# Optimization experiments

Hardware: AMD Instinct MI355X
Metric: run time of the kernel (lower is better)

Reference implementation:

```python
"""Hybrid parallel-head-group decoder (HGRN2 | gated DeltaNet | Mamba-2 SSD | retention), one inference step over DEPTH layers.

Each layer: h = h + W_out[l] @ concat_g( gate_g * mixer_g(RMSNorm(h)) ), where all four head groups read columns of ONE
combined input projection W_in[l]. A final RMSNorm follows the last layer. 16 learned meta tokens are prepended to every
prompt sequence (positions 0..15) and dropped from y_prompt; sample sequences already hold them in their recurrent state.

Inputs:
  x_prompt       (BATCH, SEQ, D_MODEL)
  x_sample       (DEC_BATCH, DEC_SEQ, D_MODEL)      tokens at positions PAST_LEN .. PAST_LEN+DEC_SEQ-1
  state_hgrn     (DEPTH, DEC_BATCH, HG_HEADS, HEAD_DIM, HEAD_DIM)   HGRN2 state S (forget/key dim, value dim)
  state_gdn      (DEPTH, DEC_BATCH, GDN_HEADS, HEAD_DIM, HEAD_DIM)  gated-delta state S (key dim, value dim)
  state_gdn_conv (DEPTH, DEC_BATCH, CONV_W-1, GDN_CONV_DIM)         last CONV_W-1 pre-conv q/k/v rows
  state_ssd      (DEPTH, DEC_BATCH, SSD_HEADS, SSD_STATE, HEAD_DIM) SSD state h (state dim, head dim)
  state_ssd_conv (DEPTH, DEC_BATCH, CONV_W-1, SSD_CONV_DIM)         last CONV_W-1 pre-conv x/B/C rows
  state_ret      (DEPTH, DEC_BATCH, RET_HEADS, HEAD_DIM, HEAD_DIM)  retention state (key dim, value dim)
  followed by the weights (per-layer arrays stacked on a leading DEPTH axis).
Returns the tuple
  (y_prompt (BATCH, SEQ, D_MODEL), y_sample (DEC_BATCH, DEC_SEQ, D_MODEL),
   new_hgrn_p, new_gdn_p, new_gdn_conv_p, new_ssd_p, new_ssd_conv_p, new_ret_p,   shapes as the state inputs with BATCH
   new_hgrn_s, new_gdn_s, new_gdn_conv_s, new_ssd_s, new_ssd_conv_s, new_ret_s)   shapes as the state inputs (DEC_BATCH)
"""
import math
import jax, jax.numpy as jnp
from jax import lax
import numpy as np

D_MODEL = 1024
BATCH = 8
SEQ = 2048
DEPTH = 4
DEC_BATCH = 128
DEC_SEQ = 1
PAST_LEN = 16384

N_MIXERS = 4
MIX_W = D_MODEL
GROUP_W = MIX_W // N_MIXERS
HEAD_DIM = 64
HG_HEADS = GROUP_W // HEAD_DIM
GDN_HEADS = GROUP_W // HEAD_DIM
SSD_HEADS = GROUP_W // HEAD_DIM
RET_HEADS = GROUP_W // HEAD_DIM
SSD_GROUPS = 2
SSD_STATE = 128
CONV_W = 4
GDN_CONV_DIM = 3 * GROUP_W
SSD_CONV_DIM = GROUP_W + 2 * SSD_GROUPS * SSD_STATE
N_META = 16
CHUNK = 64
ROPE_BASE = 10000.0
EPS = 1e-6
TINY = 1e-30
DT_MIN = 1e-3
DT_MAX = 1e-1
QK_SCALE = HEAD_DIM ** -0.5
IN_SIZES = (GROUP_W, GROUP_W, GROUP_W, GROUP_W,
            GDN_CONV_DIM, GROUP_W, GDN_HEADS, GDN_HEADS,
            SSD_CONV_DIM, GROUP_W, SSD_HEADS,
            GROUP_W, GROUP_W, GROUP_W, GROUP_W)
IN_DIM = sum(IN_SIZES)
F32 = jnp.float32


def group_rms_norm(x, w, groups):
    b, t, width = x.shape
    xg = x.astype(F32).reshape(b, t, groups, width // groups)
    xg = xg * lax.rsqrt(jnp.mean(xg * xg, axis=-1, keepdims=True) + EPS)
    return xg.reshape(b, t, width) * w


def rms_norm(x, w):
    return group_rms_norm(x, w, 1)


def group_norm(x, w, bias, groups):
    b, t, width = x.shape
    xg = x.astype(F32).reshape(b, t, groups, width // groups)
    mu = jnp.mean(xg, axis=-1, keepdims=True)
    xc = xg - mu
    xg = xc * lax.rsqrt(jnp.mean(xc * xc, axis=-1, keepdims=True) + EPS)
    return xg.reshape(b, t, width) * w + bias


def l2_normalize(x):
    return x * lax.rsqrt(jnp.sum(x * x, axis=-1, keepdims=True) + EPS)


def to_heads(x, n):
    b, t, w = x.shape
    return x.reshape(b, t, n, w // n).transpose(0, 2, 1, 3)


def from_heads(o):
    b, h, t, d = o.shape
    return o.transpose(0, 2, 1, 3).reshape(b, t, h * d)


def to_chunks(a):
    b, h, t = a.shape[:3]
    return jnp.moveaxis(a.reshape(b, h, t // CHUNK, CHUNK, *a.shape[3:]), 2, 0)


def from_chunks(o):
    o = jnp.moveaxis(o, 0, 2)
    return o.reshape(o.shape[0], o.shape[1], -1, o.shape[-1])


def masked_exp(diff, mask):
    return jnp.where(mask, jnp.exp(jnp.where(mask, diff, 0.0)), 0.0)


def causal_conv(u, ctx, w, b=None):
    full = jnp.concatenate([ctx.astype(u.dtype), u], axis=1)
    y = lax.conv_general_dilated(full, w[:, None, :].astype(u.dtype), window_strides=(1,), padding='VALID',
                                 dimension_numbers=('NWC', 'WIO', 'NWC'), feature_group_count=u.shape[-1])
    if b is not None:
        y = y + b
    return y, full[:, full.shape[1] - (CONV_W - 1):]


def rotary(x, pos):
    half = x.shape[-1] // 2
    inv_freq = 1.0 / (ROPE_BASE ** jnp.linspace(0.0, 1.0, half, dtype=F32))
    ang = pos[:, None] * inv_freq[None, :]
    cos, sin = jnp.cos(ang), jnp.sin(ang)
    x1, x2 = x[..., :half], x[..., half:]
    return jnp.concatenate([x1 * cos - x2 * sin, x2 * cos + x1 * sin], axis=-1)


def chunk_scalar_decay(S, xs):
    q, k, v, g = xs
    c = g.shape[-1]
    G = jnp.cumsum(g, axis=-1)
    causal = jnp.tril(jnp.ones((c, c), bool))
    decay = masked_exp(G[..., :, None] - G[..., None, :], causal)
    scores = jnp.einsum('bhik,bhjk->bhij', q, k) * decay
    o = (jnp.einsum('bhij,bhjv->bhiv', scores, v)
         + jnp.einsum('bhik,bhkv->bhiv', q * jnp.exp(G)[..., None], S))
    g_last = G[..., -1:]
    S_new = (jnp.exp(g_last)[..., None] * S
             + jnp.einsum('bhjk,bhjv->bhkv', k * jnp.exp(g_last - G)[..., None], v))
    return S_new, o


def step_scalar_decay(S, xs):
    q, k, v, g = xs
    S = jnp.exp(g)[..., None, None] * S + k[..., :, None] * v[..., None, :]
    return S, jnp.einsum('bhk,bhkv->bhv', q, S)


def chunk_vector_decay(S, xs):
    q, k, v, g = xs
    c = g.shape[2]
    G = jnp.cumsum(g, axis=2)
    causal = jnp.tril(jnp.ones((c, c), bool))
    diff = G[:, :, :, None, :] - G[:, :, None, :, :]
    decay = masked_exp(diff, causal[:, :, None])
    scores = jnp.einsum('bhik,bhjk,bhijk->bhij', q, k, decay)
    o = (jnp.einsum('bhij,bhjv->bhiv', scores, v)
         + jnp.einsum('bhik,bhkv->bhiv', q * jnp.exp(G), S))
    g_last = G[:, :, -1]
    S_new = (jnp.exp(g_last)[..., None] * S
             + jnp.einsum('bhjk,bhjv->bhkv', k * jnp.exp(g_last[:, :, None] - G), v))
    return S_new, o


def step_vector_decay(S, xs):
    q, k, v, g = xs
    S = jnp.exp(g)[..., None] * S + k[..., :, None] * v[..., None, :]
    return S, jnp.einsum('bhk,bhkv->bhv', q, S)


def chunk_gated_delta(S, xs):
    q, k, v, g, beta = xs
    c = g.shape[-1]
    G = jnp.cumsum(g, axis=-1)
    causal = jnp.tril(jnp.ones((c, c), bool))
    strict = jnp.tril(jnp.ones((c, c), bool), -1)
    decay = masked_exp(G[..., :, None] - G[..., None, :], causal)
    m = jnp.where(strict, jnp.einsum('bhik,bhjk->bhij', k, k) * decay * beta[..., :, None], 0.0)
    lhs = jnp.eye(c, dtype=m.dtype) + m
    rhs = jnp.concatenate([v * beta[..., None], k * (beta * jnp.exp(G))[..., None]], axis=-1)
    sol = lax.linalg.triangular_solve(lhs, rhs, left_side=True, lower=True, unit_diagonal=True)
    dv = v.shape[-1]
    u = sol[..., :dv] - jnp.einsum('bhik,bhkv->bhiv', sol[..., dv:], S)
    qk = jnp.einsum('bhik,bhjk->bhij', q, k) * decay
    o = (jnp.einsum('bhik,bhkv->bhiv', q * jnp.exp(G)[..., None], S)
         + jnp.einsum('bhij,bhjv->bhiv', qk, u))
    g_last = G[..., -1:]
    S_new = (jnp.exp(g_last)[..., None] * S
             + jnp.einsum('bhjk,bhjv->bhkv', k * jnp.exp(g_last - G)[..., None], u))
    return S_new, o


def step_gated_delta(S, xs):
    q, k, v, g, beta = xs
    S = jnp.exp(g)[..., None, None] * S
    u = beta[..., None] * (v - jnp.einsum('bhk,bhkv->bhv', k, S))
    S = S + k[..., :, None] * u[..., None, :]
    return S, jnp.einsum('bhk,bhkv->bhv', q, S)


def run_mixer(chunk_fn, step_fn, args, S0, prompt):
    if prompt:
        S, o_meta = chunk_fn(S0, tuple(a[:, :, :N_META] for a in args))
        S, o = lax.scan(chunk_fn, S, tuple(to_chunks(a[:, :, N_META:]) for a in args))
        return S, jnp.concatenate([o_meta, from_chunks(o)], axis=2)
    S, o = lax.scan(step_fn, S0, tuple(jnp.moveaxis(a, 2, 0) for a in args))
    return S, jnp.moveaxis(o, 0, 2)


def mixer(hn, pos, w_in_l, lb, hgrn_norm_w_l, gdn_conv_w_l, gdn_a_log_l, gdn_dt_bias_l, gdn_norm_w_l,
          ssd_conv_w_l, ssd_conv_b_l, ssd_a_log_l, ssd_dt_bias_l, ssd_d_l, ssd_norm_w_l,
          ret_norm_w_l, ret_norm_b_l, w_out_l,
          s_hgrn, s_gdn, gdn_ctx, s_ssd, ssd_ctx, s_ret, prompt):
    bsz, t, _ = hn.shape
    proj = jnp.einsum('btd,de->bte', hn, w_in_l)
    offsets = [int(o) for o in np.cumsum(IN_SIZES)[:-1]]
    (a_q, a_f, a_i, a_z, b_qkv, b_z, b_a, b_b, c_xbc, c_z, c_dt,
     d_q, d_k, d_v, d_z) = jnp.split(proj, offsets, axis=-1)

    a_k = (1.0 - lb) * jax.nn.sigmoid(-a_f)
    log_f = jnp.log(jnp.maximum(lb + (1.0 - lb) * jax.nn.sigmoid(a_f), TINY))
    s_hgrn, o_a = run_mixer(chunk_vector_decay, step_vector_decay,
                            (to_heads(jax.nn.silu(a_q), HG_HEADS) * QK_SCALE, to_heads(a_k, HG_HEADS),
                             to_heads(a_i, HG_HEADS), to_heads(log_f, HG_HEADS)), s_hgrn, prompt)
    y_a = group_rms_norm(from_heads(o_a), hgrn_norm_w_l, HG_HEADS) * jax.nn.silu(a_z)

    b_conv, gdn_ctx = causal_conv(b_qkv, gdn_ctx, gdn_conv_w_l)
    b_q, b_k, b_v = jnp.split(jax.nn.silu(b_conv), 3, axis=-1)
    b_g = jnp.swapaxes(-jnp.exp(gdn_a_log_l) * jax.nn.softplus(b_a + gdn_dt_bias_l), 1, 2)
    b_beta = jnp.swapaxes(jax.nn.sigmoid(b_b), 1, 2)
    s_gdn, o_b = run_mixer(chunk_gated_delta, step_gated_delta,
                           (l2_normalize(to_heads(b_q, GDN_HEADS)) * QK_SCALE, l2_normalize(to_heads(b_k, GDN_HEADS)),
                            to_heads(b_v, GDN_HEADS), b_g, b_beta), s_gdn, prompt)
    y_b = group_rms_norm(from_heads(o_b), gdn_norm_w_l, GDN_HEADS) * jax.nn.silu(b_z)

    c_conv, ssd_ctx = causal_conv(c_xbc, ssd_ctx, ssd_conv_w_l, ssd_conv_b_l)
    c_x, c_b, c_c = jnp.split(jax.nn.silu(c_conv), [GROUP_W, GROUP_W + SSD_GROUPS * SSD_STATE], axis=-1)
    dt_h = jnp.swapaxes(jax.nn.softplus(c_dt + ssd_dt_bias_l), 1, 2)
    x_h = to_heads(c_x, SSD_HEADS)
    b_h = jnp.repeat(to_heads(c_b, SSD_GROUPS), SSD_HEADS // SSD_GROUPS, axis=1)
    c_h = jnp.repeat(to_heads(c_c, SSD_GROUPS), SSD_HEADS // SSD_GROUPS, axis=1)
    s_ssd, o_c = run_mixer(chunk_scalar_decay, step_scalar_decay,
                           (c_h, b_h, x_h * dt_h[..., None], dt_h * (-jnp.exp(ssd_a_log_l))[:, None]),
                           s_ssd, prompt)
    o_c = o_c + ssd_d_l[:, None, None] * x_h
    y_c = group_rms_norm(from_heads(o_c) * jax.nn.silu(c_z), ssd_norm_w_l, SSD_GROUPS)

    ret_log_decay = jnp.log1p(-jnp.exp2(-5.0 - jnp.arange(RET_HEADS, dtype=F32)))
    ret_g = jnp.broadcast_to(ret_log_decay[None, :, None], (bsz, RET_HEADS, t))
    s_ret, o_d = run_mixer(chunk_scalar_decay, step_scalar_decay,
                           (rotary(to_heads(d_q, RET_HEADS), pos), rotary(to_heads(d_k, RET_HEADS), pos) * QK_SCALE,
                            to_heads(d_v, RET_HEADS), ret_g), s_ret, prompt)
    y_d = group_norm(from_heads(o_d), ret_norm_w_l, ret_norm_b_l, RET_HEADS) * jax.nn.silu(d_z)

    y = jnp.concatenate([y_a, y_b, y_c, y_d], axis=-1)
    out = jnp.einsum('bte,ed->btd', y, w_out_l)
    return out, (s_hgrn, s_gdn, gdn_ctx, s_ssd, ssd_ctx, s_ret)


def zero_states(bsz):
    return (jnp.zeros((bsz, HG_HEADS, HEAD_DIM, HEAD_DIM), F32),
            jnp.zeros((bsz, GDN_HEADS, HEAD_DIM, HEAD_DIM), F32),
            jnp.zeros((bsz, CONV_W - 1, GDN_CONV_DIM), F32),
            jnp.zeros((bsz, SSD_HEADS, SSD_STATE, HEAD_DIM), F32),
            jnp.zeros((bsz, CONV_W - 1, SSD_CONV_DIM), F32),
            jnp.zeros((bsz, RET_HEADS, HEAD_DIM, HEAD_DIM), F32))


def stack_states(states, i, like):
    return jnp.stack([s[i] for s in states]).astype(like.dtype)


def setup_inputs(seed: int = 0) -> dict:
    key = jax.random.key(seed)
    ks = jax.random.split(key, 28)

    def nrm(k, shape, scale):
        return scale * jax.random.normal(k, shape, F32)

    def gain(k, shape):
        return 1.0 + 0.05 * jax.random.normal(k, shape, F32)

    def a_log(k, n):
        return jnp.log(jax.random.uniform(k, (DEPTH, n), F32, 1.0, 16.0))

    def dt_bias(k, n):
        dt = jnp.exp(jax.random.uniform(k, (DEPTH, n), F32, math.log(DT_MIN), math.log(DT_MAX)))
        return dt + jnp.log(-jnp.expm1(-dt))

    return {
        'x_prompt': nrm(ks[0], (BATCH, SEQ, D_MODEL), 1.0),
        'x_sample': nrm(ks[1], (DEC_BATCH, DEC_SEQ, D_MODEL), 1.0),
        'state_hgrn': nrm(ks[2], (DEPTH, DEC_BATCH, HG_HEADS, HEAD_DIM, HEAD_DIM), 0.5),
        'state_gdn': nrm(ks[3], (DEPTH, DEC_BATCH, GDN_HEADS, HEAD_DIM, HEAD_DIM), 0.5),
        'state_gdn_conv': nrm(ks[4], (DEPTH, DEC_BATCH, CONV_W - 1, GDN_CONV_DIM), 1.0),
        'state_ssd': nrm(ks[5], (DEPTH, DEC_BATCH, SSD_HEADS, SSD_STATE, HEAD_DIM), 0.5),
        'state_ssd_conv': nrm(ks[6], (DEPTH, DEC_BATCH, CONV_W - 1, SSD_CONV_DIM), 1.0),
        'state_ret': nrm(ks[7], (DEPTH, DEC_BATCH, RET_HEADS, HEAD_DIM, HEAD_DIM), 2.0),
        'meta_tokens': nrm(ks[8], (N_META, D_MODEL), 1.0),
        'norm_w': gain(ks[9], (DEPTH, D_MODEL)),
        'w_in': nrm(ks[10], (DEPTH, D_MODEL, IN_DIM), D_MODEL ** -0.5),
        'hgrn_lb_logits': nrm(ks[11], (DEPTH, GROUP_W), 0.5),
        'hgrn_norm_w': gain(ks[12], (DEPTH, GROUP_W)),
        'gdn_conv_w': nrm(ks[13], (DEPTH, CONV_W, GDN_CONV_DIM), CONV_W ** -0.5),
        'gdn_a_log': a_log(ks[14], GDN_HEADS),
        'gdn_dt_bias': dt_bias(ks[15], GDN_HEADS),
        'gdn_norm_w': gain(ks[16], (DEPTH, GROUP_W)),
        'ssd_conv_w': nrm(ks[17], (DEPTH, CONV_W, SSD_CONV_DIM), CONV_W ** -0.5),
        'ssd_conv_b': nrm(ks[18], (DEPTH, SSD_CONV_DIM), 0.02),
        'ssd_a_log': a_log(ks[19], SSD_HEADS),
        'ssd_dt_bias': dt_bias(ks[20], SSD_HEADS),
        'ssd_d': gain(ks[21], (DEPTH, SSD_HEADS)),
        'ssd_norm_w': gain(ks[22], (DEPTH, GROUP_W)),
        'ret_norm_w': gain(ks[23], (DEPTH, GROUP_W)),
        'ret_norm_b': nrm(ks[24], (DEPTH, GROUP_W), 0.02),
        'w_out': nrm(ks[25], (DEPTH, MIX_W, D_MODEL), MIX_W ** -0.5),
        'final_norm_w': gain(ks[26], (D_MODEL,)),
    }


def reference(x_prompt, x_sample, state_hgrn, state_gdn, state_gdn_conv, state_ssd, state_ssd_conv, state_ret,
              meta_tokens, norm_w, w_in, hgrn_lb_logits, hgrn_norm_w, gdn_conv_w, gdn_a_log, gdn_dt_bias, gdn_norm_w,
              ssd_conv_w, ssd_conv_b, ssd_a_log, ssd_dt_bias, ssd_d, ssd_norm_w, ret_norm_w, ret_norm_b,
              w_out, final_norm_w):
    bsz = x_prompt.shape[0]
    lb_w = jax.nn.softmax(hgrn_lb_logits.astype(F32), axis=0)
    lb_all = jnp.maximum(jnp.cumsum(lb_w, axis=0) - lb_w[0], 0.0)

    meta = jnp.broadcast_to(meta_tokens.astype(F32)[None], (bsz, N_META, D_MODEL))
    hp = jnp.concatenate([meta, x_prompt.astype(F32)], axis=1)
    hs = x_sample.astype(F32)
    pos_p = jnp.arange(hp.shape[1], dtype=F32)
    pos_s = PAST_LEN + jnp.arange(hs.shape[1], dtype=F32)

    st_p, st_s = [], []
    for l in range(DEPTH):
        lw = (w_in[l], lb_all[l], hgrn_norm_w[l], gdn_conv_w[l], gdn_a_log[l], gdn_dt_bias[l], gdn_norm_w[l],
              ssd_conv_w[l], ssd_conv_b[l], ssd_a_log[l], ssd_dt_bias[l], ssd_d[l], ssd_norm_w[l],
              ret_norm_w[l], ret_norm_b[l], w_out[l])
        dp, sp = mixer(rms_norm(hp, norm_w[l]), pos_p, *lw, *zero_states(bsz), True)
        hp = hp + dp
        past = tuple(a[l].astype(F32) for a in (state_hgrn, state_gdn, state_gdn_conv,
                                                 state_ssd, state_ssd_conv, state_ret))
        ds, ss = mixer(rms_norm(hs, norm_w[l]), pos_s, *lw, *past, False)
        hs = hs + ds
        st_p.append(sp)
        st_s.append(ss)

    y_prompt = rms_norm(hp[:, N_META:], final_norm_w).astype(x_prompt.dtype)
    y_sample = rms_norm(hs, final_norm_w).astype(x_sample.dtype)
    return (y_prompt, y_sample,
            stack_states(st_p, 0, state_hgrn), stack_states(st_p, 1, state_gdn),
            stack_states(st_p, 2, state_gdn_conv), stack_states(st_p, 3, state_ssd),
            stack_states(st_p, 4, state_ssd_conv), stack_states(st_p, 5, state_ret),
            stack_states(st_s, 0, state_hgrn), stack_states(st_s, 1, state_gdn),
            stack_states(st_s, 2, state_gdn_conv), stack_states(st_s, 3, state_ssd),
            stack_states(st_s, 4, state_ssd_conv), stack_states(st_s, 5, state_ret))
```

## Files before the change

### kernel.hip

```cpp
#include <hip/hip_runtime.h>
#include <hip/hip_cooperative_groups.h>
#include <cstdio>
#include <cstdint>

#define LAS __attribute__((address_space(3)))
typedef unsigned short bf16_t;
typedef short bf16x8 __attribute__((ext_vector_type(8)));
typedef float f32x4 __attribute__((ext_vector_type(4)));
typedef unsigned u32x4 __attribute__((ext_vector_type(4)));
typedef unsigned u32x2 __attribute__((ext_vector_type(2)));

constexpr int DM = 1024, NB = 8, SEQ = 2048, DEPTH = 4, DECB = 128, NMETA = 16, TP = SEQ + NMETA;
constexpr int MP = NB * TP;
constexpr int MROWS = MP + DECB;
constexpr int IN_DIM = 4108, NBIG = 4096, NSM = 12;
constexpr int PASTLEN = 16384;
constexpr float EPSF = 1e-6f;
constexpr int PC_AQ = 0, PC_AF = 256, PC_AI = 512, PC_AZ = 768, PC_BQKV = 1024, PC_BZ = 1792, PC_CXBC = 2048, PC_CZ = 2816, PC_DQ = 3072, PC_DK = 3328, PC_DV = 3584, PC_DZ = 3840;

constexpr size_t WS_BAR = 0;
constexpr size_t WS_WINT = 16384;
constexpr size_t WS_WOUTT = WS_WINT + (size_t)NBIG * DM * 2;
constexpr size_t WS_WSM = WS_WOUTT + (size_t)DM * DM * 2;
constexpr size_t WS_LB = WS_WSM + (size_t)DEPTH * NSM * DM * 4;
constexpr size_t WS_ROT = WS_LB + (size_t)DEPTH * 256 * 4;
constexpr size_t ROT_BYTES = ((size_t)(TP + 1) * 64 * 4 + 255) / 256 * 256;
constexpr size_t WS_H = WS_ROT + ROT_BYTES;
constexpr size_t WS_HB = WS_H + (size_t)MROWS * DM * 4;
constexpr size_t WS_RS = WS_HB + (size_t)MROWS * DM * 2;
constexpr size_t WS_PSM = WS_RS + (size_t)MROWS * 4;
constexpr size_t WS_PROJ = WS_PSM + (size_t)MROWS * NSM * 4;
constexpr size_t WS_Y = WS_PROJ + (size_t)MROWS * NBIG * 2;
constexpr size_t WS_E = WS_Y + (size_t)MROWS * DM * 2;
constexpr size_t WS_END = WS_E + (size_t)NB * 33 * 4 * 41728;

constexpr size_t O_YP = 0;
constexpr size_t O_YS = O_YP + (size_t)NB * SEQ * DM;
constexpr size_t O_HGRN_P = O_YS + (size_t)DECB * DM;
constexpr size_t O_GDN_P = O_HGRN_P + (size_t)DEPTH * NB * 4 * 64 * 64;
constexpr size_t O_GCONV_P = O_GDN_P + (size_t)DEPTH * NB * 4 * 64 * 64;
constexpr size_t O_SSD_P = O_GCONV_P + (size_t)DEPTH * NB * 3 * 768;
constexpr size_t O_SCONV_P = O_SSD_P + (size_t)DEPTH * NB * 4 * 128 * 64;
constexpr size_t O_RET_P = O_SCONV_P + (size_t)DEPTH * NB * 3 * 768;
constexpr size_t O_HGRN_S = O_RET_P + (size_t)DEPTH * NB * 4 * 64 * 64;
constexpr size_t O_GDN_S = O_HGRN_S + (size_t)DEPTH * DECB * 4 * 64 * 64;
constexpr size_t O_GCONV_S = O_GDN_S + (size_t)DEPTH * DECB * 4 * 64 * 64;
constexpr size_t O_SSD_S = O_GCONV_S + (size_t)DEPTH * DECB * 3 * 768;
constexpr size_t O_SCONV_S = O_SSD_S + (size_t)DEPTH * DECB * 4 * 128 * 64;
constexpr size_t O_RET_S = O_SCONV_S + (size_t)DEPTH * DECB * 3 * 768;
constexpr size_t O_END = O_RET_S + (size_t)DEPTH * DECB * 4 * 64 * 64;

struct Params {
    const float* x_prompt; const float* x_sample;
    const float* st_hgrn; const float* st_gdn; const float* st_gconv; const float* st_ssd; const float* st_sconv; const float* st_ret;
    const float* meta; const float* norm_w; const float* w_in; const float* lb_logits; const float* hgrn_norm_w;
    const float* gdn_conv_w; const float* gdn_a_log; const float* gdn_dt_bias; const float* gdn_norm_w;
    const float* ssd_conv_w; const float* ssd_conv_b; const float* ssd_a_log; const float* ssd_dt_bias; const float* ssd_d; const float* ssd_norm_w;
    const float* ret_norm_w; const float* ret_norm_b; const float* w_out; const float* final_norm_w;
    float* out; unsigned char* ws;
};

__device__ __forceinline__ float bf2f(bf16_t b) { return __uint_as_float(((unsigned)b) << 16); }
__device__ __forceinline__ bf16_t f2bf(float f) { unsigned u = __float_as_uint(f); u += 0x7FFFu + ((u >> 16) & 1u); return (bf16_t)(u >> 16); }
__device__ __forceinline__ unsigned pack_bf2(float lo, float hi) { return (unsigned)f2bf(lo) | ((unsigned)f2bf(hi) << 16); }
__device__ __forceinline__ float sigmoid_f(float x) { return 1.0f / (1.0f + __expf(-x)); }
__device__ __forceinline__ float silu_f(float x) { return x / (1.0f + __expf(-x)); }
__device__ __forceinline__ float softplus_f(float x) { return x > 20.0f ? x : log1pf(__expf(x)); }
__device__ __forceinline__ void lds_barrier() { asm volatile("s_waitcnt lgkmcnt(0)" ::: "memory"); __builtin_amdgcn_s_barrier(); asm volatile("" ::: "memory"); }
__device__ __forceinline__ int opaque_tid() { int t = threadIdx.x; asm volatile("" : "+v"(t)); return t; }
__device__ __forceinline__ float lane_xor(float v, int k, int lane) { return __int_as_float(__builtin_amdgcn_ds_bpermute((lane ^ k) << 2, __float_as_int(v))); }
__device__ __forceinline__ float lane_up(float v, int k, int lane) { return __int_as_float(__builtin_amdgcn_ds_bpermute(((lane - k) & 63) << 2, __float_as_int(v))); }
template <int CTRL> __device__ __forceinline__ float dpp_mov(float v) { return __int_as_float(__builtin_amdgcn_update_dpp(0, __float_as_int(v), CTRL, 0xf, 0xf, true)); }
__device__ __forceinline__ float sum4(float v) { v += dpp_mov<0xB1>(v); v += dpp_mov<0x4E>(v); return v; }
__device__ __forceinline__ float sum8(float v) { v = sum4(v); v += dpp_mov<0x141>(v); return v; }
__device__ __forceinline__ float sum16(float v) { v = sum8(v); v += dpp_mov<0x140>(v); return v; }
__device__ __forceinline__ float wave_sum(float v, int lane) { v = sum16(v); v += lane_xor(v, 16, lane); v += lane_xor(v, 32, lane); return v; }


#define XB_TMO      128
#define XB_XCNT(j)  (256  + 64 * (j))
#define XB_XSUB(j)  (1280 + 64 * (j))
#define XB_XGEN(j)  (2304 + 64 * (j))
#define XB_TOP      3328
#define XB_TOPGEN   3392
#define XCD_BAR_WORDS 3456
#define XB_SPIN_CAP (1u << 22)
__device__ __forceinline__ unsigned xb_ld(unsigned* p)              { return __hip_atomic_load(p, __ATOMIC_RELAXED, __HIP_MEMORY_SCOPE_AGENT); }
__device__ __forceinline__ unsigned xb_add(unsigned* p, unsigned v) { return __hip_atomic_fetch_add(p, v, __ATOMIC_RELAXED, __HIP_MEMORY_SCOPE_AGENT); }
__device__ __forceinline__ unsigned xb_xcc_id() { return (unsigned)__builtin_amdgcn_s_getreg((3 << 11) | 20) & 0xFu; }
#define XB_SPIN(cond, bar) do { unsigned _sp = 0; while (cond) { __builtin_amdgcn_s_sleep(1); \
    if ((++_sp & 255u) == 0u) { if (xb_ld(&(bar)[XB_TMO])) break; if (_sp > XB_SPIN_CAP) { atomicAdd(&(bar)[XB_TMO], 1u); break; } } } } while (0)
struct XcdBarrier { unsigned* bar; unsigned x; volatile LAS unsigned* st; };
__device__ __forceinline__ XcdBarrier xcd_barrier_post(unsigned* bar, volatile LAS unsigned* st) {
    XcdBarrier b; b.bar = bar; b.x = xb_xcc_id(); b.st = st;
    if (threadIdx.x == 0) (void)xb_add(&bar[XB_XCNT(b.x)], 1u);
    return b;
}
__device__ __forceinline__ void xcd_barrier_complete(unsigned* bar, unsigned x, unsigned& nloc, unsigned& nx) {
    const unsigned G = gridDim.x * gridDim.y * gridDim.z;
    unsigned sum, cnt, mine, sp = 0u;
    for (;;) {
        sum = 0u; cnt = 0u; mine = 0u;
#pragma unroll
        for (unsigned j = 0; j < 16; ++j) { const unsigned c = xb_ld(&bar[XB_XCNT(j)]); sum += c; cnt += (c > 0u) ? 1u : 0u; mine = (j == x) ? c : mine; }
        if (sum == G) break;
        __builtin_amdgcn_s_sleep(1);
        if ((++sp & 255u) == 0u) { if (xb_ld(&bar[XB_TMO])) break; if (sp > XB_SPIN_CAP) { atomicAdd(&bar[XB_TMO], 1u); break; } }
    }
    nloc = mine > 0u ? mine : 1u; nx = cnt > 0u ? cnt : 1u;
}
__device__ __forceinline__ void xcd_barrier(const XcdBarrier& b0) {
    asm volatile("s_waitcnt vmcnt(0)" ::: "memory");
    __syncthreads();
    if (threadIdx.x == 0) {
        XcdBarrier b = b0; { unsigned x = xb_xcc_id(); asm volatile("" : "+s"(x)); b.x = x; }
        unsigned* bar = b.bar;
        __builtin_amdgcn_s_waitcnt(0);
        unsigned nloc = b.st[0], nx = b.st[1];
        if (nloc == 0u) { xcd_barrier_complete(bar, b.x, nloc, nx); b.st[0] = nloc; b.st[1] = nx; }
        const unsigned old = xb_add(&bar[XB_XSUB(b.x)], 1u);
        const unsigned gen = old / nloc;
        if (old + 1u == (gen + 1u) * nloc) {
            __builtin_amdgcn_fence(__ATOMIC_RELEASE, "agent");
            asm volatile("s_waitcnt vmcnt(0)" ::: "memory");
            const unsigned og = xb_add(&bar[XB_TOP], 1u);
            const unsigned tg = og / nx;
            if (og + 1u == (tg + 1u) * nx) xb_add(&bar[XB_TOPGEN], 1u);
            else XB_SPIN(xb_ld(&bar[XB_TOPGEN]) == tg, bar);
            __builtin_amdgcn_fence(__ATOMIC_ACQUIRE, "agent");
            xb_add(&bar[XB_XGEN(b.x)], 1u);
            asm volatile("s_waitcnt vmcnt(0)" ::: "memory");
        } else {
            XB_SPIN(xb_ld(&bar[XB_XGEN(b.x)]) == gen, bar);
            __builtin_amdgcn_fence(__ATOMIC_ACQUIRE, "agent");
            asm volatile("s_waitcnt vmcnt(0)" ::: "memory");
        }
    }
    __syncthreads();
}

namespace pg8 {
constexpr int BM = 256, BK = 64, HALF = 128, HTB = HALF * BK * 2, STAGE_BYTES = 8 * HTB, NXCD = 8, WGM = 8;
__host__ __device__ __forceinline__ int lds_byte(int r, int c) { const int st = (r >> 4) * 2 + (c >> 5), rr = r & 15, cc = c & 31, ob = rr * 64 + cc * 2; return st * 1024 + (ob ^ (((ob >> 9) & 1) << 5)); }
__host__ __device__ __forceinline__ void stage_rc(int b, int& R, int& C) { const int st = b / 1024, sb = b % 1024, swz = sb ^ (((sb >> 9) & 1) << 5); R = (st >> 1) * 16 + swz / 64; C = (st & 1) * 32 + (swz % 64) / 2; }
__host__ __device__ __forceinline__ int perm32(int rho) { const int n = rho >> 4, i = rho & 15; return 8 * (i >> 2) + 4 * n + (i & 3); }
struct Unit { int pm, pn; };
struct Gemm { const bf16_t* A; const bf16_t* Bt; int M, N, K; };
struct StaticOrder {
    int nM, nN, nwg, G, c;
    __host__ __device__ void init(int M, int N, int G_, int c_) { nM = M / BM; nN = N / BM; nwg = nM * nN; G = G_; c = c_; }
    __host__ __device__ bool next(int i, Unit& u) const {
        const long L = (long)i * G + c; if (L >= nwg) return false;
        int wgid = (int)L; { const int q = nwg / NXCD, r = nwg % NXCD, xcd = wgid % NXCD, off = wgid / NXCD; wgid = (xcd < r ? xcd * (q + 1) : r * (q + 1) + (xcd - r) * q) + off; }
        const int nig = WGM * nN, gid = wgid / nig, fm = gid * WGM, gsz = (nM - fm) < WGM ? (nM - fm) : WGM;
        u.pm = fm + ((wgid % nig) % gsz); u.pn = (wgid % nig) / gsz; return true;
    }
    __device__ __forceinline__ void a_ready(const Unit&) const {}
    __device__ __forceinline__ void done(const Unit&) const {}
};
typedef float f32x2_t __attribute__((ext_vector_type(2)));
typedef __bf16 bf16x2n_t __attribute__((ext_vector_type(2)));
__device__ __forceinline__ unsigned cvt_pk_bf16(float lo, float hi) { const f32x2_t f = {lo, hi}; return __builtin_bit_cast(unsigned, __builtin_convertvector(f, bf16x2n_t)); }

struct EpiProj {
    static constexpr bool PERM = true, AFTER_DRAIN = false;
    bf16_t* O; int ldc; const float* rs;
    __device__ __forceinline__ void operator()(const f32x4 (&acc)[2][2][4][2], const Unit& u, int wr, int wc, int fr, int fq) const {
        const int row0 = u.pm * BM + wr * 64 + fr; const int col0 = u.pn * BM + wc * 32 + 8 * fq;
#pragma unroll
        for (int ai = 0; ai < 2; ++ai)
#pragma unroll
            for (int m = 0; m < 4; ++m) { const int row = row0 + ai * HALF + m * 16; const float s = rs[row]; bf16_t* rowp = O + (size_t)row * ldc + col0;
#pragma unroll
                for (int bj = 0; bj < 2; ++bj) { const f32x4 v0 = acc[ai][bj][m][0] * s, v1 = acc[ai][bj][m][1] * s;
                    u32x4 w; w.x = cvt_pk_bf16(v0[0], v0[1]); w.y = cvt_pk_bf16(v0[2], v0[3]); w.z = cvt_pk_bf16(v1[0], v1[1]); w.w = cvt_pk_bf16(v1[2], v1[3]);
                    *(u32x4*)(rowp + bj * HALF) = w; } }
    }
};
struct EpiResid {
    static constexpr bool PERM = false, AFTER_DRAIN = false;
    float* C; int ldc;
    __device__ __forceinline__ void operator()(const f32x4 (&acc)[2][2][4][2], const Unit& u, int wr, int wc, int fr, int fq) const {
        const int row0 = u.pm * BM + wr * 64 + fr, col0 = u.pn * BM + wc * 32 + 4 * fq;
#pragma unroll
        for (int ai = 0; ai < 2; ++ai)
#pragma unroll
            for (int m = 0; m < 4; ++m) { float* rowp = C + (size_t)(row0 + ai * HALF + m * 16) * ldc + col0;
#pragma unroll
                for (int bj = 0; bj < 2; ++bj)
#pragma unroll
                    for (int n = 0; n < 2; ++n) { f32x4* p = (f32x4*)(rowp + bj * HALF + n * 16); *p = *p + acc[ai][bj][m][n]; } }
    }
};

template <class Epi, class Sched>
__device__ __forceinline__ void gemm_phase(LAS unsigned char* lds, const Gemm g, const Sched& S, const Epi& E) {
    const int tid = opaque_tid(), wid = __builtin_amdgcn_readfirstlane(tid >> 6), lane = tid & 63, wr = wid >> 2, wc = wid & 3, fr = lane & 15, fq = lane >> 4;
    const int K = g.K, nt = K / BK;
    unsigned voffA[2], voffB[2];
#pragma unroll
    for (int i = 0; i < 2; ++i) { int R, C; stage_rc(tid * 16 + i * 8192, R, C); const int Rb = Epi::PERM ? ((R & ~31) + perm32(R & 31)) : R;
        voffA[i] = (unsigned)(R * K + C) * 2u; voffB[i] = (unsigned)(Rb * K + C) * 2u; }
    const size_t kstep = (size_t)(BK * 2);
    const size_t hstep = (size_t)HALF * K * 2;
    const size_t tstep = 2 * hstep;
    const unsigned ldsw = (unsigned)wid * 1024u;
    const int aoff = lds_byte(wr * 64 + fr, fq * 8), boff = lds_byte(wc * 32 + fr, fq * 8);
#define PG8_SA(b, h) (((b) * 2 + (h)) * HTB)
#define PG8_SB(b, h) ((4 + (b) * 2 + (h)) * HTB)
#define PG8_STAGE(bufoff, gbase, voff) do { _Pragma("unroll") for (int _i = 0; _i < 2; ++_i) \
        __builtin_amdgcn_global_load_lds((const unsigned*)((const char*)(gbase) + (voff)[_i]), (LAS unsigned*)(lds + (bufoff) + ldsw + _i * 8192), 16, 0, 0); } while (0)
#define PG8_LDA(dst, b, h) do { _Pragma("unroll") for (int m = 0; m < 4; ++m) _Pragma("unroll") for (int k = 0; k < 2; ++k) dst[m][k] = *(const LAS bf16x8*)(lds + PG8_SA(b, h) + aoff + m * 2048 + k * 1024); } while (0)
#define PG8_LDB(dst, b, h) do { _Pragma("unroll") for (int n = 0; n < 2; ++n) _Pragma("unroll") for (int k = 0; k < 2; ++k) dst[n][k] = *(const LAS bf16x8*)(lds + PG8_SB(b, h) + boff + n * 2048 + k * 1024); } while (0)
#define PG8_MMA(ai, bj, At, Bt) do { __builtin_amdgcn_s_setprio(1); _Pragma("unroll") for (int m = 0; m < 4; ++m) _Pragma("unroll") for (int n = 0; n < 2; ++n) _Pragma("unroll") for (int k = 0; k < 2; ++k) \
        acc[ai][bj][m][n] = __builtin_amdgcn_mfma_f32_16x16x32_bf16(Bt[n][k], At[m][k], acc[ai][bj][m][n], 0, 0, 0); __builtin_amdgcn_s_setprio(0); } while (0)
#define PG8_WAIT_V(n) asm volatile("s_waitcnt vmcnt(" #n ")" ::: "memory")
#define PG8_WAIT_L(n) asm volatile("s_waitcnt lgkmcnt(" #n ")" ::: "memory")
#define PG8_BAR __builtin_amdgcn_s_barrier()
#define PG8_SCHED __builtin_amdgcn_sched_barrier(0)
    Unit cur, nxt; int ui = 0;
    if (!S.next(0, cur)) return;
    f32x4 acc[2][2][4][2];
#pragma unroll
    for (int a = 0; a < 2; ++a)
#pragma unroll
        for (int b = 0; b < 2; ++b)
#pragma unroll
            for (int m = 0; m < 4; ++m)
#pragma unroll
                for (int n = 0; n < 2; ++n) acc[a][b][m][n] = (f32x4){0.f, 0.f, 0.f, 0.f};
    bf16x8 At[4][2], B0[2][2], B1[2][2];
    const char* cA = (const char*)g.A + (size_t)cur.pm * tstep; const char* cB = (const char*)g.Bt + (size_t)cur.pn * tstep;
    S.a_ready(cur);
    PG8_STAGE(PG8_SB(0, 0), cB, voffB); PG8_STAGE(PG8_SA(0, 0), cA, voffA); PG8_STAGE(PG8_SB(0, 1), cB + hstep, voffB); PG8_STAGE(PG8_SA(0, 1), cA + hstep, voffA);
    if (wr == 1) PG8_BAR;
    PG8_WAIT_V(4); PG8_BAR;
    PG8_STAGE(PG8_SB(1, 0), cB + kstep, voffB); PG8_STAGE(PG8_SA(1, 0), cA + kstep, voffA); PG8_STAGE(PG8_SB(1, 1), cB + hstep + kstep, voffB);
    PG8_WAIT_V(6); PG8_BAR;
    for (;;) {
        const bool has_next = S.next(ui + 1, nxt);
        const char* nA = has_next ? (const char*)g.A + (size_t)nxt.pm * tstep : cA; const char* nB = has_next ? (const char*)g.Bt + (size_t)nxt.pn * tstep : cB;
        for (int t = 0; t < nt; t += 2) {
            const bool last = (t == nt - 2);
            const char* a1 = cA + (size_t)(t + 1) * kstep;
            const char* a2 = last ? nA : cA + (size_t)(t + 2) * kstep; const char* b2 = last ? nB : cB + (size_t)(t + 2) * kstep;
            const char* a3 = a2 + kstep; const char* b3 = b2 + kstep;
            if (last && has_next) S.a_ready(nxt);
            PG8_LDB(B0, 0, 0); PG8_SCHED; PG8_LDA(At, 0, 0); PG8_STAGE(PG8_SA(1, 1), a1 + hstep, voffA);
            PG8_WAIT_L(8); PG8_BAR; PG8_WAIT_L(0); PG8_MMA(0, 0, At, B0); PG8_BAR; PG8_SCHED;
            PG8_LDB(B1, 0, 1); PG8_STAGE(PG8_SB(0, 0), b2, voffB);
            PG8_BAR; PG8_WAIT_L(0); PG8_MMA(0, 1, At, B1); PG8_BAR;
            PG8_LDA(At, 0, 1); PG8_STAGE(PG8_SA(0, 0), a2, voffA);
            PG8_BAR; PG8_WAIT_L(0); PG8_MMA(1, 0, At, B0); PG8_BAR; PG8_SCHED;
            PG8_STAGE(PG8_SB(0, 1), b2 + hstep, voffB);
            PG8_WAIT_V(6); PG8_BAR; PG8_MMA(1, 1, At, B1); PG8_BAR;
            PG8_LDB(B0, 1, 0); PG8_SCHED; PG8_LDA(At, 1, 0); PG8_STAGE(PG8_SA(0, 1), a2 + hstep, voffA);
            PG8_WAIT_L(8); PG8_BAR; PG8_WAIT_L(0); PG8_MMA(0, 0, At, B0); PG8_BAR; PG8_SCHED;
            PG8_LDB(B1, 1, 1); PG8_STAGE(PG8_SB(1, 0), b3, voffB);
            PG8_BAR; PG8_WAIT_L(0); PG8_MMA(0, 1, At, B1); PG8_BAR;
            PG8_LDA(At, 1, 1); PG8_STAGE(PG8_SA(1, 0), a3, voffA);
            PG8_BAR; PG8_WAIT_L(0); PG8_MMA(1, 0, At, B0); PG8_BAR; PG8_SCHED;
            PG8_STAGE(PG8_SB(1, 1), b3 + hstep, voffB);
            PG8_WAIT_V(6); PG8_BAR; PG8_MMA(1, 1, At, B1); PG8_BAR;
        }
        if constexpr (!Epi::AFTER_DRAIN) { E(acc, cur, wr, wc, fr, fq); S.done(cur); }
        if (!has_next) break;
#pragma unroll
        for (int a = 0; a < 2; ++a)
#pragma unroll
            for (int b = 0; b < 2; ++b)
#pragma unroll
                for (int m = 0; m < 4; ++m)
#pragma unroll
                    for (int n = 0; n < 2; ++n) acc[a][b][m][n] = (f32x4){0.f, 0.f, 0.f, 0.f};
        cur = nxt; cA = nA; cB = nB; ++ui;
    }
    PG8_WAIT_V(0);
    if (wr == 0) PG8_BAR;
    PG8_BAR;
#undef PG8_SA
#undef PG8_SB
#undef PG8_STAGE
#undef PG8_LDA
#undef PG8_LDB
#undef PG8_MMA
#undef PG8_WAIT_V
#undef PG8_WAIT_L
#undef PG8_BAR
#undef PG8_SCHED
}
}

__device__ __forceinline__ int win_col(int n) { return n < 2048 ? n : (n < 3072 ? n + 8 : n + 12); }
__device__ __forceinline__ int win_smcol(int j) { return j < 8 ? 2048 + j : 3080 + (j - 8); }

__device__ __forceinline__ void convert_weights(const Params& p, int l_in, int l_out, LAS float* tile  , int tid, int blk, int nblk) {
    const int tiles_in = l_in >= 0 ? 64 * 16 : 0, tiles_out = l_out >= 0 ? 16 * 16 : 0;
    for (int t = blk; t < tiles_in + tiles_out; t += nblk) {
        const float* src; bf16_t* dst; int ld, n0, k0; const float* scale;
        if (t < tiles_in) { n0 = (t / 16) * 64; k0 = (t % 16) * 64; src = p.w_in + (size_t)l_in * DM * IN_DIM + win_col(n0); ld = IN_DIM; dst = (bf16_t*)(p.ws + WS_WINT); scale = p.norm_w + l_in * DM; }
        else { const int r = t - tiles_in; n0 = (r / 16) * 64; k0 = (r % 16) * 64; src = p.w_out + (size_t)l_out * DM * DM + n0; ld = DM; dst = (bf16_t*)(p.ws + WS_WOUTT); scale = nullptr; }
        __syncthreads();
#pragma unroll
        for (int n_ = 0; n_ < 8; ++n_) { const int e = tid + 512 * n_; const int kk = e >> 6, nn = e & 63; float v = src[(size_t)(k0 + kk) * ld + nn]; if (scale) v *= scale[k0 + kk]; tile[kk * 65 + nn] = v; }
        __syncthreads();
#pragma unroll
        for (int n_ = 0; n_ < 4; ++n_) { const int e = tid + 512 * n_; const int nn = e >> 5, kp = (e & 31) * 2; const unsigned w = pack_bf2(tile[kp * 65 + nn], tile[(kp + 1) * 65 + nn]);
            *(unsigned*)(dst + (size_t)(n0 + nn) * DM + k0 + kp) = w; }
    }
    __syncthreads();
}

__device__ void ph_prep(const Params& p_in, LAS unsigned char* lds_in, int blk, int nblk) {
    Params p = p_in; asm volatile("" : "+s"(p.ws), "+s"(p.out));
    LAS unsigned char* lds = lds_in; asm volatile("" : "+s"(lds));

    const int tid = opaque_tid();
    LAS float* tile = (LAS float*)lds;
    convert_weights(p, 0, 0, tile, tid, blk, nblk);
    for (int e = blk * 512 + tid; e < DEPTH * NSM * DM; e += nblk * 512) { const int l = e / (NSM * DM), r = e % (NSM * DM), j = r / DM, k = r % DM;
        ((float*)(p.ws + WS_WSM))[e] = p.w_in[(size_t)l * DM * IN_DIM + (size_t)k * IN_DIM + win_smcol(j)] * p.norm_w[l * DM + k]; }
    for (int c = blk * 512 + tid; c < 256; c += nblk * 512) { float lg[DEPTH], mx = -1e30f;
#pragma unroll
        for (int l = 0; l < DEPTH; ++l) { lg[l] = p.lb_logits[l * 256 + c]; mx = fmaxf(mx, lg[l]); }
        float s = 0.f;
#pragma unroll
        for (int l = 0; l < DEPTH; ++l) { lg[l] = expf(lg[l] - mx); s += lg[l]; }
        float cum = 0.f; const float w0 = lg[0] / s;
#pragma unroll
        for (int l = 0; l < DEPTH; ++l) { cum += lg[l] / s; ((float*)(p.ws + WS_LB))[l * 256 + c] = fmaxf(cum - w0, 0.f); } }
    for (int e = blk * 512 + tid; e < (TP + 1) * 32; e += nblk * 512) { const int pi = e >> 5, i = e & 31; const double pos = pi < TP ? (double)pi : (double)PASTLEN;
        const float invf = (float)(1.0 / pow(10000.0, (double)((float)i / 31.0f)));
        const double rev = pos * (double)invf * 0.15915494309189535; const float fr = (float)(rev - rint(rev));
        ((float*)(p.ws + WS_ROT))[e * 2 + 0] = __builtin_amdgcn_cosf(fr); ((float*)(p.ws + WS_ROT))[e * 2 + 1] = __builtin_amdgcn_sinf(fr); }
    float* h = (float*)(p.ws + WS_H);
    for (int e = blk * 512 + tid; e < MROWS * (DM / 4); e += nblk * 512) { const int row = e >> 8, c4 = (e & 255) * 4; const float* src;
        if (row < MP) { const int b = row / TP, t = row % TP; src = t < NMETA ? p.meta + t * DM : p.x_prompt + ((size_t)b * SEQ + (t - NMETA)) * DM; } else src = p.x_sample + (size_t)(row - MP) * DM;
        *(f32x4*)(h + (size_t)row * DM + c4) = *(const f32x4*)(src + c4); }
}

__device__ void ph_rownorm(const Params& p_in, int layer, int blk, int nblk) {
    Params p = p_in; asm volatile("" : "+s"(p.ws), "+s"(p.out));

    const int tid = opaque_tid(), wid = tid >> 6, lane = tid & 63;
    const float* h = (const float*)(p.ws + WS_H); bf16_t* hb = (bf16_t*)(p.ws + WS_HB); float* rs = (float*)(p.ws + WS_RS); float* psm = (float*)(p.ws + WS_PSM);
    const float* wsm = (const float*)(p.ws + WS_WSM) + (size_t)layer * NSM * DM;
    for (int row = blk * 8 + wid; row < MROWS; row += nblk * 8) {
        f32x4 v[4]; float ss = 0.f;
#pragma unroll
        for (int j = 0; j < 4; ++j) { v[j] = *(const f32x4*)(h + (size_t)row * DM + j * 256 + lane * 4); ss += v[j][0] * v[j][0] + v[j][1] * v[j][1] + v[j][2] * v[j][2] + v[j][3] * v[j][3]; }
        ss = wave_sum(ss, lane); const float r = rsqrtf(ss * (1.0f / DM) + EPSF);
#pragma unroll
        for (int j = 0; j < 4; ++j) { u32x2 w; w.x = pack_bf2(v[j][0], v[j][1]); w.y = pack_bf2(v[j][2], v[j][3]); *(u32x2*)(hb + (size_t)row * DM + j * 256 + lane * 4) = w; }
        float mine = 0.f;
        for (int q = 0; q < NSM; ++q) { float d = 0.f;
#pragma unroll
            for (int j = 0; j < 4; ++j) { const f32x4 w = *(const f32x4*)(wsm + q * DM + j * 256 + lane * 4); d += v[j][0] * w[0] + v[j][1] * w[1] + v[j][2] * w[2] + v[j][3] * w[3]; }
            d = wave_sum(d, lane); if (lane == q) mine = d * r; }
        if (lane < NSM) psm[(size_t)row * NSM + lane] = mine;
        if (lane == 0) rs[row] = r;
    }
}

__device__ void ph_gemm_in(const Params& p_in, int layer, LAS unsigned char* lds_in, int blk, int nblk) {
    Params p = p_in; asm volatile("" : "+s"(p.ws), "+s"(p.out));
    LAS unsigned char* lds = lds_in; asm volatile("" : "+s"(lds));

    pg8::Gemm g{(const bf16_t*)(p.ws + WS_HB), (const bf16_t*)(p.ws + WS_WINT), MROWS, NBIG, DM};
    pg8::StaticOrder S; S.init(MROWS, NBIG, nblk, blk);
    pg8::EpiProj E{(bf16_t*)(p.ws + WS_PROJ), NBIG, (const float*)(p.ws + WS_RS)};
    pg8::gemm_phase<pg8::EpiProj, pg8::StaticOrder>(lds, g, S, E);
}
__device__ void ph_gemm_out(const Params& p_in, int layer, LAS unsigned char* lds_in, int blk, int nblk) {
    Params p = p_in; asm volatile("" : "+s"(p.ws), "+s"(p.out));
    LAS unsigned char* lds = lds_in; asm volatile("" : "+s"(lds));

    pg8::Gemm g{(const bf16_t*)(p.ws + WS_Y), (const bf16_t*)(p.ws + WS_WOUTT), MROWS, DM, DM};
    pg8::StaticOrder S; S.init(MROWS, DM, nblk, blk);
    pg8::EpiResid E{(float*)(p.ws + WS_H), DM};
    pg8::gemm_phase<pg8::EpiResid, pg8::StaticOrder>(lds, g, S, E);
}

constexpr int TB = 16;
struct MixLds {
    static constexpr int QS = 0, KS = QS + TB * 128, VS = KS + TB * 128, DS = VS + TB * 128, ZS = DS + TB * 128, XS = ZS + TB * 128, OS = XS + TB * 128, BS = OS + TB * 128, SC = BS + TB * 2, END = SC + TB * 2;
};

struct SeqInfo { int row0, T, dec, b; };
__device__ __forceinline__ SeqInfo seq_info(int s) { SeqInfo q; if (s < NB) { q.row0 = s * TP; q.T = TP; q.dec = 0; q.b = s; } else { q.row0 = MP + (s - NB); q.T = 1; q.dec = 1; q.b = s - NB; } return q; }

__device__ __forceinline__ float preconv(const bf16_t* proj, const SeqInfo& q, int t, int col, const float* ctx  , int ch) {
    if (t >= 0) return bf2f(proj[(size_t)(q.row0 + t) * NBIG + col]);
    return ctx ? ctx[(3 + t) * 768 + ch] : 0.f;
}

template <int DK, int NV, bool DELTA, bool VECDEC>
__device__ __forceinline__ void recur_batch(float (&S)[DK / (64 / NV)], LAS float* L, int nb, int wid, int lane) {
    constexpr int KQ = 64 / NV, KR = DK / KQ, DVT = 8 * NV;
    const int kq = lane / NV, vv = lane % NV, vcol = wid * NV + vv, hh = vcol >> 6;
    for (int t = 0; t < nb; ++t) {
        float kk[KR], qq[KR];
#pragma unroll
        for (int i = 0; i < KR; ++i) { kk[i] = L[MixLds::KS + t * 128 + kq * KR + i]; qq[i] = L[MixLds::QS + t * 128 + kq * KR + i]; }
        const float v = L[MixLds::VS + t * 128 + vcol];
        if (DELTA) {
            const float dec = L[MixLds::DS + t * 128 + hh]; float pk = 0.f;
#pragma unroll
            for (int i = 0; i < KR; ++i) { S[i] *= dec; pk += kk[i] * S[i]; }
#pragma unroll
            for (int o = NV; o < 64; o <<= 1) pk += lane_xor(pk, o, lane);
            const float u = L[MixLds::BS + t] * (v - pk);
#pragma unroll
            for (int i = 0; i < KR; ++i) S[i] += kk[i] * u;
        } else if (VECDEC) {
#pragma unroll
            for (int i = 0; i < KR; ++i) S[i] = L[MixLds::DS + t * 128 + kq * KR + i] * S[i] + kk[i] * v;
        } else {
            const float dec = L[MixLds::DS + t * 128 + hh];
#pragma unroll
            for (int i = 0; i < KR; ++i) S[i] = dec * S[i] + kk[i] * v;
        }
        float po = 0.f;
#pragma unroll
        for (int i = 0; i < KR; ++i) po += qq[i] * S[i];
#pragma unroll
        for (int o = NV; o < 64; o <<= 1) po += lane_xor(po, o, lane);
        if (kq == 0) L[MixLds::OS + t * 128 + vcol] = po;
    }
    (void)DVT;
}

template <int MIX>
__device__ void mixer_item(const Params& p, int layer, int s, int hu  , LAS float* L) {
    constexpr int DK = MIX == 2 ? 128 : 64, NV = MIX == 2 ? 16 : 8, KQ = 64 / NV, KR = DK / KQ, DVT = 8 * NV;
    const int tid = opaque_tid(), wid = tid >> 6, lane = tid & 63;
    const SeqInfo q = seq_info(s);
    const bf16_t* proj = (const bf16_t*)(p.ws + WS_PROJ); const float* psm = (const float*)(p.ws + WS_PSM); bf16_t* y = (bf16_t*)(p.ws + WS_Y);
    const float* lb = (const float*)(p.ws + WS_LB) + layer * 256; const float* rot = (const float*)(p.ws + WS_ROT);
    const int kq = lane / NV, vv = lane % NV, vcol = wid * NV + vv, hh = vcol >> 6;
    const int head = MIX == 2 ? hu * 2 + hh : hu;
    const float* ctx = nullptr; const float* cw = nullptr;
    if (MIX == 1) { cw = p.gdn_conv_w + (size_t)layer * 4 * 768; if (q.dec) ctx = p.st_gconv + ((size_t)layer * DECB + q.b) * 3 * 768; }
    if (MIX == 2) { cw = p.ssd_conv_w + (size_t)layer * 4 * 768; if (q.dec) ctx = p.st_sconv + ((size_t)layer * DECB + q.b) * 3 * 768; }
    float S[KR];
    {
        const float* st = MIX == 0 ? p.st_hgrn : MIX == 1 ? p.st_gdn : MIX == 2 ? p.st_ssd : p.st_ret;
#pragma unroll
        for (int i = 0; i < KR; ++i) S[i] = q.dec ? st[(((size_t)layer * DECB + q.b) * 4 + head) * DK * 64 + (size_t)(kq * KR + i) * 64 + (vcol & 63)] : 0.f;
    }
    float hc0 = 0.f, hc1 = 0.f;
    if (MIX == 1) { hc0 = -__expf(p.gdn_a_log[layer * 4 + hu]); hc1 = p.gdn_dt_bias[layer * 4 + hu]; }
    if (MIX == 3) { hc0 = 1.0f - exp2f(-5.0f - (float)hu); }

    for (int t0 = 0; t0 < q.T; t0 += TB) {
        const int nb = min(TB, q.T - t0);
        __syncthreads();
        if (MIX == 0) {
            for (int e = tid; e < nb * 64; e += 512) { const int t = e >> 6, d = e & 63, c = hu * 64 + d; const bf16_t* pr = proj + (size_t)(q.row0 + t0 + t) * NBIG;
                const float aq = bf2f(pr[PC_AQ + c]), af = bf2f(pr[PC_AF + c]), ai = bf2f(pr[PC_AI + c]), az = bf2f(pr[PC_AZ + c]), l_ = lb[c];
                L[MixLds::QS + t * 128 + d] = silu_f(aq) * 0.125f; L[MixLds::KS + t * 128 + d] = (1.0f - l_) * sigmoid_f(-af); L[MixLds::DS + t * 128 + d] = l_ + (1.0f - l_) * sigmoid_f(af);
                L[MixLds::VS + t * 128 + d] = ai; L[MixLds::ZS + t * 128 + d] = az; }
        } else if (MIX == 1) {
            for (int e = tid; e < nb * 192; e += 512) { const int t = e / 192, r = e % 192, part = r >> 6, d = r & 63, ch = part * 256 + hu * 64 + d, col = PC_BQKV + ch; const int tt = t0 + t;
                float a = 0.f;
#pragma unroll
                for (int j = 0; j < 4; ++j) a += cw[j * 768 + ch] * preconv(proj, q, tt - 3 + j, col, ctx, ch);
                a = silu_f(a);
                L[(part == 0 ? MixLds::QS : part == 1 ? MixLds::KS : MixLds::VS) + t * 128 + d] = a; }
            for (int e = tid; e < nb * 64; e += 512) { const int t = e >> 6, d = e & 63; L[MixLds::ZS + t * 128 + d] = bf2f(proj[(size_t)(q.row0 + t0 + t) * NBIG + PC_BZ + hu * 64 + d]); }
            if (tid < nb) { const float* ps = psm + (size_t)(q.row0 + t0 + tid) * NSM; const float g = hc0 * softplus_f(ps[hu] + hc1);
                L[MixLds::DS + tid * 128 + 0] = __expf(g); L[MixLds::BS + tid] = sigmoid_f(ps[4 + hu]); }
            __syncthreads();
            if (tid < nb * 2) { const int t = tid >> 1, which = tid & 1; const LAS float* src = L + (which ? MixLds::KS : MixLds::QS) + t * 128; float ss = 0.f;
                for (int d = 0; d < 64; ++d) ss += src[d] * src[d];
                L[MixLds::SC + tid] = rsqrtf(ss + EPSF) * (which ? 1.0f : 0.125f); }
            __syncthreads();
            for (int e = tid; e < nb * 128; e += 512) { const int t = e >> 7, r = e & 127, which = r >> 6, d = r & 63; L[(which ? MixLds::KS : MixLds::QS) + t * 128 + d] *= L[MixLds::SC + t * 2 + which]; }
        } else if (MIX == 2) {
            if (tid < nb * 2) { const int t = tid >> 1, h2 = tid & 1, hd = hu * 2 + h2; const float dt = softplus_f(psm[(size_t)(q.row0 + t0 + t) * NSM + 8 + hd] + p.ssd_dt_bias[layer * 4 + hd]);
                L[MixLds::BS + tid] = dt; L[MixLds::DS + t * 128 + h2] = __expf(-dt * __expf(p.ssd_a_log[layer * 4 + hd])); }
            __syncthreads();
            for (int e = tid; e < nb * 384; e += 512) { const int t = e / 384, r = e % 384, part = r >> 7, j = r & 127, ch = part * 256 + hu * 128 + j, col = PC_CXBC + ch; const int tt = t0 + t;
                float a = p.ssd_conv_b[layer * 768 + ch];
#pragma unroll
                for (int jj = 0; jj < 4; ++jj) a += cw[jj * 768 + ch] * preconv(proj, q, tt - 3 + jj, col, ctx, ch);
                a = silu_f(a);
                if (part == 0) { L[MixLds::XS + t * 128 + j] = a; L[MixLds::VS + t * 128 + j] = a * L[MixLds::BS + t * 2 + (j >> 6)]; }
                else if (part == 1) L[MixLds::KS + t * 128 + j] = a; else L[MixLds::QS + t * 128 + j] = a; }
            for (int e = tid; e < nb * 128; e += 512) { const int t = e >> 7, j = e & 127; L[MixLds::ZS + t * 128 + j] = bf2f(proj[(size_t)(q.row0 + t0 + t) * NBIG + PC_CZ + hu * 128 + j]); }
        } else {
            for (int e = tid; e < nb * 32; e += 512) { const int t = e >> 5, i = e & 31; const bf16_t* pr = proj + (size_t)(q.row0 + t0 + t) * NBIG; const int pidx = q.dec ? TP : (t0 + t);
                const float cs = rot[(pidx * 32 + i) * 2], sn = rot[(pidx * 32 + i) * 2 + 1];
                const float q1 = bf2f(pr[PC_DQ + hu * 64 + i]), q2 = bf2f(pr[PC_DQ + hu * 64 + 32 + i]), k1 = bf2f(pr[PC_DK + hu * 64 + i]), k2 = bf2f(pr[PC_DK + hu * 64 + 32 + i]);
                L[MixLds::QS + t * 128 + i] = q1 * cs - q2 * sn; L[MixLds::QS + t * 128 + 32 + i] = q2 * cs + q1 * sn;
                L[MixLds::KS + t * 128 + i] = (k1 * cs - k2 * sn) * 0.125f; L[MixLds::KS + t * 128 + 32 + i] = (k2 * cs + k1 * sn) * 0.125f; }
            for (int e = tid; e < nb * 64; e += 512) { const int t = e >> 6, d = e & 63; const bf16_t* pr = proj + (size_t)(q.row0 + t0 + t) * NBIG;
                L[MixLds::VS + t * 128 + d] = bf2f(pr[PC_DV + hu * 64 + d]); L[MixLds::ZS + t * 128 + d] = bf2f(pr[PC_DZ + hu * 64 + d]); }
            if (tid < nb) L[MixLds::DS + tid * 128] = hc0;
        }
        __syncthreads();
        recur_batch<DK, NV, MIX == 1, MIX == 0>(S, L, nb, wid, lane);
        __syncthreads();
        for (int t = wid; t < nb; t += 8) {
            const size_t yrow = (size_t)(q.row0 + t0 + t) * DM;
            if (MIX == 0 || MIX == 1) { const float o = L[MixLds::OS + t * 128 + lane]; const float ms = wave_sum(o * o, lane) * (1.0f / 64.0f);
                const float w = (MIX == 0 ? p.hgrn_norm_w : p.gdn_norm_w)[layer * 256 + hu * 64 + lane];
                y[yrow + (MIX == 0 ? 0 : 256) + hu * 64 + lane] = f2bf(o * rsqrtf(ms + EPSF) * w * silu_f(L[MixLds::ZS + t * 128 + lane])); }
            else if (MIX == 2) { float u[2]; float ss = 0.f;
#pragma unroll
                for (int r = 0; r < 2; ++r) { const int j = lane + 64 * r; const float o = L[MixLds::OS + t * 128 + j] + p.ssd_d[layer * 4 + hu * 2 + r] * L[MixLds::XS + t * 128 + j]; u[r] = o * silu_f(L[MixLds::ZS + t * 128 + j]); ss += u[r] * u[r]; }
                const float sc = rsqrtf(wave_sum(ss, lane) * (1.0f / 128.0f) + EPSF);
#pragma unroll
                for (int r = 0; r < 2; ++r) { const int j = lane + 64 * r; y[yrow + 512 + hu * 128 + j] = f2bf(u[r] * sc * p.ssd_norm_w[layer * 256 + hu * 128 + j]); } }
            else { const float o = L[MixLds::OS + t * 128 + lane]; const float mu = wave_sum(o, lane) * (1.0f / 64.0f); const float dv = o - mu; const float var = wave_sum(dv * dv, lane) * (1.0f / 64.0f);
                const int c = hu * 64 + lane;
                y[yrow + 768 + c] = f2bf((dv * rsqrtf(var + EPSF) * p.ret_norm_w[layer * 256 + c] + p.ret_norm_b[layer * 256 + c]) * silu_f(L[MixLds::ZS + t * 128 + lane])); }
        }
    }
    {
        float* so = p.out + (q.dec ? (MIX == 0 ? O_HGRN_S : MIX == 1 ? O_GDN_S : MIX == 2 ? O_SSD_S : O_RET_S) : (MIX == 0 ? O_HGRN_P : MIX == 1 ? O_GDN_P : MIX == 2 ? O_SSD_P : O_RET_P));
        const int nbt = q.dec ? DECB : NB;
#pragma unroll
        for (int i = 0; i < KR; ++i) so[(((size_t)layer * nbt + q.b) * 4 + head) * DK * 64 + (size_t)(kq * KR + i) * 64 + (vcol & 63)] = S[i];
    }
    if (MIX == 1 || MIX == 2) {
        float* co = p.out + (q.dec ? (MIX == 1 ? O_GCONV_S : O_SCONV_S) : (MIX == 1 ? O_GCONV_P : O_SCONV_P)) + ((size_t)layer * (q.dec ? DECB : NB) + q.b) * 3 * 768;
        const int nch = MIX == 1 ? 192 : 384;
        for (int e = tid; e < 3 * nch; e += 512) { const int r = e / nch, c = e % nch; int ch;
            if (MIX == 1) ch = (c >> 6) * 256 + hu * 64 + (c & 63); else ch = (c >> 7) * 256 + hu * 128 + (c & 127);
            co[r * 768 + ch] = preconv(proj, q, q.T - 3 + r, (MIX == 1 ? PC_BQKV : PC_CXBC) + ch, ctx, ch); }
    }
    (void)DVT;
}

constexpr int NCHUNK = 33;
constexpr int LDP = 72;
constexpr int LDP2 = 136;
constexpr int OSP = 68;
typedef short bf16x4 __attribute__((ext_vector_type(4)));
__device__ __forceinline__ f32x4 mfma16(bf16x8 a, bf16x8 b, f32x4 c) { return __builtin_amdgcn_mfma_f32_16x16x32_bf16(a, b, c, 0, 0, 0); }
__device__ __forceinline__ float fexp2(float x) { return __builtin_amdgcn_exp2f(x); }
__device__ __forceinline__ bf16x8 frag_ld(const LAS bf16_t* t, int pitch, int row, int col) { return *(const LAS bf16x8*)(t + row * pitch + col); }
__device__ __forceinline__ bf16x8 frag_ld_perm(const LAS bf16_t* t, int pitch, int row, int k0, int q) {
    const bf16x4 lo = *(const LAS bf16x4*)(t + row * pitch + k0 + 4 * q), hi = *(const LAS bf16x4*)(t + row * pitch + k0 + 16 + 4 * q);
    return __builtin_shufflevector(lo, hi, 0, 1, 2, 3, 4, 5, 6, 7);
}
__device__ __forceinline__ bf16x8 pack_acc2(const f32x4& a, const f32x4& b) {
    u32x4 w; w.x = pg8::cvt_pk_bf16(a[0], a[1]); w.y = pg8::cvt_pk_bf16(a[2], a[3]); w.z = pg8::cvt_pk_bf16(b[0], b[1]); w.w = pg8::cvt_pk_bf16(b[2], b[3]);
    return __builtin_bit_cast(bf16x8, w);
}
__device__ __forceinline__ void st_bf4(LAS bf16_t* dst, const f32x4& v) { u32x2 w; w.x = pg8::cvt_pk_bf16(v[0], v[1]); w.y = pg8::cvt_pk_bf16(v[2], v[3]); *(LAS u32x2*)dst = w; }
__device__ __forceinline__ void unpack_bf8(const u32x4& w, float* a) { const unsigned x[4] = {w.x, w.y, w.z, w.w};
#pragma unroll
    for (int k = 0; k < 4; ++k) { a[2 * k] = __uint_as_float(x[k] << 16); a[2 * k + 1] = __uint_as_float(x[k] & 0xffff0000u); } }
__device__ __forceinline__ u32x4 pack_bf8(const float* a) { u32x4 w; w.x = pg8::cvt_pk_bf16(a[0], a[1]); w.y = pg8::cvt_pk_bf16(a[2], a[3]); w.z = pg8::cvt_pk_bf16(a[4], a[5]); w.w = pg8::cvt_pk_bf16(a[6], a[7]); return w; }

constexpr size_t HR_QF = 0, HR_OI = 8192, HR_DS = 16384, HR_VEC = 24576, HR_UNIT = 25088;
constexpr size_t SS_QF = 0, SS_HEAD = 16384  , SS_VEC = 65536  , SS_UNIT = 66560;
constexpr size_t GD_U = 0, GD_W = 8192, GD_Q = 16384, GD_P = 24576, GD_K = 32768, GD_VEC = 40960, GD_UNIT = 41728;
constexpr size_t YOFF_R = 37748736;
static_assert((size_t)NB * NCHUNK * 2 * SS_UNIT <= YOFF_R && YOFF_R + (size_t)NB * NCHUNK * 4 * HR_UNIT <= (size_t)NB * SEQ * DM * 4 && (size_t)NB * NCHUNK * 4 * HR_UNIT <= (size_t)MROWS * DM * 2 && (size_t)NB * NCHUNK * 4 * GD_UNIT == WS_END - WS_E, "scratch map");
__device__ __forceinline__ unsigned char* rec_hgrn(const Params& p, int b, int c, int h) { return p.ws + WS_HB + (size_t)((b * NCHUNK + c) * 4 + h) * HR_UNIT; }
__device__ __forceinline__ unsigned char* rec_ret(const Params& p, int b, int c, int h) { return (unsigned char*)(p.out + O_YP) + YOFF_R + (size_t)((b * NCHUNK + c) * 4 + h) * HR_UNIT; }
__device__ __forceinline__ unsigned char* rec_gdn(const Params& p, int b, int c, int h) { return p.ws + WS_E + (size_t)((b * NCHUNK + c) * 4 + h) * GD_UNIT; }
__device__ __forceinline__ unsigned char* rec_ssd(const Params& p, int b, int c, int g) { return (unsigned char*)(p.out + O_YP) + (size_t)((b * NCHUNK + c) * 2 + g) * SS_UNIT; }
__device__ __forceinline__ bf16x8 frag_scale(const bf16x8& f, const float (&sc)[8]) { const u32x4 w = __builtin_bit_cast(u32x4, f); float a[8]; unpack_bf8(w, a);
#pragma unroll
    for (int e = 0; e < 8; ++e) a[e] *= sc[e];
    return __builtin_bit_cast(bf16x8, pack_bf8(a)); }
__device__ __forceinline__ void st_acc_bf4(unsigned char* dst, const f32x4& v) { u32x2 w; w.x = pg8::cvt_pk_bf16(v[0], v[1]); w.y = pg8::cvt_pk_bf16(v[2], v[3]); *(u32x2*)dst = w; }
__device__ __forceinline__ f32x4 ld_acc_bf4(const unsigned char* src) { const u32x2 w = *(const u32x2*)src; return (f32x4){__uint_as_float(w.x << 16), __uint_as_float(w.x & 0xffff0000u), __uint_as_float(w.y << 16), __uint_as_float(w.y & 0xffff0000u)}; }

template <int NR> struct Raw192 {
    static constexpr int NP = NR * 24, PPT = (NP + 511) / 512;
    u32x4 pc[PPT]; float sv[2];
    __device__ __forceinline__ void load(const bf16_t* projb, int tfirst, int col0, int col1, int col2, int tid) {
#pragma unroll
        for (int k = 0; k < PPT; ++k) { const int id = min(tid + 512 * k, NP - 1), row = id / 24, seg = id % 24, part = seg >> 3, t = tfirst + row;
            const u32x4 v = *(const u32x4*)(projb + (size_t)max(t, 0) * NBIG + (part == 0 ? col0 : part == 1 ? col1 : col2) + (seg & 7) * 8);
            pc[k] = t >= 0 ? v : (u32x4){0u, 0u, 0u, 0u}; }
    }
    __device__ __forceinline__ void to_lds(LAS bf16_t* T  , int tid) const {
#pragma unroll
        for (int k = 0; k < PPT; ++k) { const int id = tid + 512 * k; if (id < NP) *(LAS u32x4*)(T + (id / 24) * 192 + (id % 24) * 8) = pc[k]; }
    }
};
__device__ __forceinline__ void unit_bch(int v, int& b, int& c, int& h) { b = v / (NCHUNK * 4); c = (v >> 2) % NCHUNK; h = v & 3; }

struct RetRaw { Raw192<64> q; u32x4 rt[2];
    __device__ __forceinline__ void load(const Params& p, int v, int tid) { int b, c, h; unit_bch(v, b, c, h); const int t0 = 64 * c - 48;
        q.load((const bf16_t*)(p.ws + WS_PROJ) + (size_t)(b * TP) * NBIG, t0, PC_DQ + h * 64, PC_DK + h * 64, PC_DV + h * 64, tid);
#pragma unroll
        for (int k = 0; k < 2; ++k) { const int id = tid + 512 * k, row = id >> 4, sg = id & 15; rt[k] = *(const u32x4*)((const float*)(p.ws + WS_ROT) + (size_t)max(t0 + row, 0) * 64 + sg * 4); } }
};
struct RetLds { static constexpr int QS = 0, KS = QS + 64 * LDP * 2, KT = KS + 64 * LDP * 2, VT = KT + 64 * LDP * 2, VH = VT + 64 * LDP * 2, PS = VH + 64 * LDP * 2, RAW = PS + 64 * LDP * 2, ROT = RAW + 64 * 192 * 2, END = ROT + 64 * 64 * 4; };
__device__ void ret_pre_unit(const Params& p, int layer, int v_this, int v_next, RetRaw& RR, LAS unsigned char* lds) {
    int b, c, hu; unit_bch(v_this, b, c, hu);
    const int tid = opaque_tid(), wid = tid >> 6, lane = tid & 63, fq = lane >> 4, fc = lane & 15;
    LAS bf16_t* Qs = (LAS bf16_t*)(lds + RetLds::QS); LAS bf16_t* Ks = (LAS bf16_t*)(lds + RetLds::KS); LAS bf16_t* KT = (LAS bf16_t*)(lds + RetLds::KT);
    LAS bf16_t* VT = (LAS bf16_t*)(lds + RetLds::VT); LAS bf16_t* VH = (LAS bf16_t*)(lds + RetLds::VH); LAS bf16_t* Ps = (LAS bf16_t*)(lds + RetLds::PS);
    LAS bf16_t* RawT = (LAS bf16_t*)(lds + RetLds::RAW); LAS float* RotT = (LAS float*)(lds + RetLds::ROT);
    const float lg2 = log2f(1.0f - exp2f(-5.0f - (float)hu));
    const int i0 = c == 0 ? 48 : 0, nlast = 64 - i0;
    unsigned char* rec = rec_ret(p, b, c, hu);
    lds_barrier();
    RR.q.to_lds(RawT, tid);
#pragma unroll
    for (int k = 0; k < 2; ++k) *(LAS u32x4*)(RotT + (tid + 512 * k) * 4) = RR.rt[k];
    if (v_next >= 0) RR.load(p, v_next, tid);
    lds_barrier();
#pragma unroll
    for (int n_ = 0; n_ < 4; ++n_) { const int e = tid + 512 * n_; const int i = e >> 5, d = e & 31; float qa, qb, ka, kb;
        { const LAS bf16_t* pr = RawT + i * 192; const float cs = RotT[i * 64 + 2 * d], sn = RotT[i * 64 + 2 * d + 1];
            const float q1 = bf2f(pr[d]), q2 = bf2f(pr[32 + d]), k1 = bf2f(pr[64 + d]), k2 = bf2f(pr[96 + d]);
            const float mk = i >= i0 ? 1.0f : 0.0f;
            qa = (q1 * cs - q2 * sn) * mk; qb = (q2 * cs + q1 * sn) * mk; ka = (k1 * cs - k2 * sn) * (0.125f * mk); kb = (k2 * cs + k1 * sn) * (0.125f * mk); }
        Qs[i * LDP + d] = f2bf(qa); Qs[i * LDP + 32 + d] = f2bf(qb); Ks[i * LDP + d] = f2bf(ka); Ks[i * LDP + 32 + d] = f2bf(kb);
        KT[d * LDP + i] = f2bf(ka); KT[(d + 32) * LDP + i] = f2bf(kb); }
#pragma unroll
    for (int n_ = 0; n_ < 8; ++n_) { const int e = tid + 512 * n_; const int i = e >> 6, d = e & 63;
        float v = bf2f(RawT[i * 192 + 128 + d]); v = i >= i0 ? v : 0.f; const float vh = v * fexp2((float)(63 - i) * lg2);
        VT[d * LDP + i] = f2bf(v); VH[d * LDP + i] = f2bf(vh); }
    lds_barrier();
#pragma unroll
    for (int tt = 0; tt < 2; ++tt) { const int t = wid * 2 + tt, I = t >> 2, J = t & 3; f32x4 acc = (f32x4){0.f, 0.f, 0.f, 0.f};
        if (J <= I) {
#pragma unroll
            for (int s = 0; s < 2; ++s) acc = mfma16(frag_ld(Ks, LDP, 16 * J + fc, 32 * s + 8 * fq), frag_ld(Qs, LDP, 16 * I + fc, 32 * s + 8 * fq), acc); }
        const int i = 16 * I + fc;
#pragma unroll
        for (int r = 0; r < 4; ++r) { const int j = 16 * J + 4 * fq + r; acc[r] = (j <= i && j >= i0) ? acc[r] * fexp2((float)(i - j) * lg2) : 0.f; }
        st_bf4(Ps + i * LDP + 16 * J + 4 * fq, acc); }
    lds_barrier();
    { const int w = wid & 3; bf16x8 bb[2];
#pragma unroll
        for (int s = 0; s < 2; ++s) bb[s] = frag_ld(wid < 4 ? VT : VH, LDP, 16 * w + fc, 32 * s + 8 * fq);
        const LAS bf16_t* At = wid < 4 ? Ps : KT; unsigned char* dst = rec + (wid < 4 ? HR_OI : HR_DS);
#pragma unroll
        for (int m = 0; m < 4; ++m) { f32x4 acc = (f32x4){0.f, 0.f, 0.f, 0.f};
#pragma unroll
            for (int s = 0; s < 2; ++s) acc = mfma16(frag_ld(At, LDP, 16 * m + fc, 32 * s + 8 * fq), bb[s], acc);
            st_acc_bf4(dst + ((size_t)(w * 4 + m) * 64 + lane) * 8, acc); }
        { const float eg = fexp2((float)max(16 * (wid >> 1) + fc - i0 + 1, 0) * lg2); const float sc[8] = {eg, eg, eg, eg, eg, eg, eg, eg};
            *(bf16x8*)(rec + HR_QF + ((size_t)wid * 64 + lane) * 16) = frag_scale(frag_ld_perm(Qs, LDP, 16 * (wid >> 1) + fc, 32 * (wid & 1), fq), sc); }
        if (tid < 64) { float* gv = (float*)(rec + HR_VEC); gv[64 + tid] = fexp2((float)nlast * lg2); } }
}

struct HgLds { static constexpr int LS = 0  , KR = LS + 16384  , QR = KR + 16384  , QT = QR + 16384, QH = QT + 64 * LDP * 2, KT = QH + 64 * LDP * 2  ,
    KHT = KT + 160 * LDP * 2, VT = KHT + 64 * LDP * 2, PS = VT + 64 * LDP * 2, AV = PS + 64 * LDP * 2, RAW = AV + 256, END = RAW + 64 * 192 * 2; };
struct HgRaw { Raw192<64> q;
    __device__ __forceinline__ void load(const Params& p, int v, int tid) { int b, c, h; unit_bch(v, b, c, h);
        q.load((const bf16_t*)(p.ws + WS_PROJ) + (size_t)(b * TP) * NBIG, 64 * c - 48, PC_AQ + h * 64, PC_AF + h * 64, PC_AI + h * 64, tid); }
};
__device__ void hgrn_pre_unit(const Params& p, int layer, int v_this, int v_next, HgRaw& RR, LAS unsigned char* lds) {
    int b, c, hu; unit_bch(v_this, b, c, hu);
    const int tid = opaque_tid(), wid = tid >> 6, lane = tid & 63, fq = lane >> 4, fc = lane & 15;
    LAS float* Ls = (LAS float*)(lds + HgLds::LS); LAS float* Kr = (LAS float*)(lds + HgLds::KR); LAS float* Qr = (LAS float*)(lds + HgLds::QR);
    LAS bf16_t* Qt = (LAS bf16_t*)(lds + HgLds::QT); LAS bf16_t* Qh = (LAS bf16_t*)(lds + HgLds::QH); LAS bf16_t* Kt = (LAS bf16_t*)(lds + HgLds::KT); LAS bf16_t* KhT = (LAS bf16_t*)(lds + HgLds::KHT);
    LAS bf16_t* VT = (LAS bf16_t*)(lds + HgLds::VT); LAS bf16_t* Ps = (LAS bf16_t*)(lds + HgLds::PS); LAS float* Av = (LAS float*)(lds + HgLds::AV);
    LAS bf16_t* RawT = (LAS bf16_t*)(lds + HgLds::RAW);
    const float lbv = ((const float*)(p.ws + WS_LB))[layer * 256 + hu * 64 + lane];
    const int i0 = c == 0 ? 48 : 0;
    unsigned char* rec = rec_hgrn(p, b, c, hu);
    lds_barrier();
    RR.q.to_lds(RawT, tid);
    if (v_next >= 0) RR.load(p, v_next, tid);
    lds_barrier();
    if (wid < 4) { float acc = 0.f; float afr[16];
#pragma unroll
        for (int ii = 0; ii < 16; ++ii) { const int i = 16 * wid + ii; afr[ii] = bf2f(RawT[i * 192 + 64 + lane]); }
#pragma unroll
        for (int ii = 0; ii < 16; ++ii) { const int i = 16 * wid + ii; float kk;
            { float af = afr[ii]; af = fminf(fmaxf(af, -30.f), 30.f);
                const float e = __expf(-af), sg = __builtin_amdgcn_rcpf(1.0f + e); const float f = lbv + (1.0f - lbv) * sg; const bool ok = i >= i0; kk = ok ? (1.0f - lbv) * e * sg : 0.f; acc += ok ? __log2f(fmaxf(f, 1e-30f)) : 0.f; }
            Ls[i * 64 + lane] = acc; Kr[i * 64 + lane] = kk; } }
    else {
#pragma unroll
        for (int n_ = 0; n_ < 16; ++n_) { const int e = tid - 256 + 256 * n_; const int i = e >> 6, d = e & 63;
            const LAS bf16_t* pr = RawT + i * 192; float q = silu_f(bf2f(pr[d])) * 0.125f, v = bf2f(pr[128 + d]); if (i < i0) { q = 0.f; v = 0.f; }
            Qr[i * 64 + d] = q; VT[d * LDP + i] = f2bf(v); } }
    lds_barrier();
#pragma unroll 2
    for (int n_ = 0; n_ < 8; ++n_) { const int e = tid + 512 * n_; const int i = e >> 6, d = e & 63, I = i >> 4;
        const float T0 = Ls[15 * 64 + d], T1 = Ls[31 * 64 + d], T2 = Ls[47 * 64 + d], T3 = Ls[63 * 64 + d];
        const float Bi = I == 0 ? 0.f : I == 1 ? T0 : I == 2 ? T0 + T1 : T0 + T1 + T2; const float Li = Ls[i * 64 + d], Gi = Bi + Li, Gl = T0 + T1 + T2 + T3;
        const float q = Qr[i * 64 + d], k = Kr[i * 64 + d];
        Qt[i * LDP + d] = f2bf(q * fexp2(Li)); Qh[i * LDP + d] = f2bf(q * fexp2(Gi)); KhT[d * LDP + i] = f2bf(k * fexp2(Gl - Gi));
        float Bp = Bi;
        Kt[((I == 0 ? 0 : I == 1 ? 16 : I == 2 ? 48 : 96) + i) * LDP + d] = f2bf(k * fexp2(Bp - Gi));
        if (I <= 0) { Bp = T0; Kt[(16 + i) * LDP + d] = f2bf(k * fexp2(Bp - Gi)); }
        if (I <= 1) { Bp = T0 + T1; Kt[(48 + i) * LDP + d] = f2bf(k * fexp2(Bp - Gi)); }
        if (I <= 2) { Bp = T0 + T1 + T2; Kt[(96 + i) * LDP + d] = f2bf(k * fexp2(Bp - Gi)); }
        if (i == 0) Av[d] = fexp2(Gl); }
    lds_barrier();
#pragma unroll
    for (int tt = 0; tt < 2; ++tt) { const int t = wid * 2 + tt, I = t >> 2, J = t & 3; f32x4 acc = (f32x4){0.f, 0.f, 0.f, 0.f};
        if (J <= I) { const int kb = (I == 0 ? 0 : I == 1 ? 16 : I == 2 ? 48 : 96) + 16 * J;
#pragma unroll
            for (int s = 0; s < 2; ++s) acc = mfma16(frag_ld(Kt, LDP, kb + fc, 32 * s + 8 * fq), frag_ld(Qt, LDP, 16 * I + fc, 32 * s + 8 * fq), acc); }
        const int i = 16 * I + fc;
#pragma unroll
        for (int r = 0; r < 4; ++r) { const int j = 16 * J + 4 * fq + r; acc[r] = (j <= i) ? acc[r] : 0.f; }
        st_bf4(Ps + i * LDP + 16 * J + 4 * fq, acc); }
    lds_barrier();
    { const int w = wid & 3; bf16x8 bb[2];
#pragma unroll
        for (int s = 0; s < 2; ++s) bb[s] = frag_ld(VT, LDP, 16 * w + fc, 32 * s + 8 * fq);
        const LAS bf16_t* At = wid < 4 ? Ps : KhT; unsigned char* dst = rec + (wid < 4 ? HR_OI : HR_DS);
#pragma unroll
        for (int m = 0; m < 4; ++m) { f32x4 acc = (f32x4){0.f, 0.f, 0.f, 0.f};
#pragma unroll
            for (int s = 0; s < 2; ++s) acc = mfma16(frag_ld(At, LDP, 16 * m + fc, 32 * s + 8 * fq), bb[s], acc);
            st_acc_bf4(dst + ((size_t)(w * 4 + m) * 64 + lane) * 8, acc); }
        *(bf16x8*)(rec + HR_QF + ((size_t)wid * 64 + lane) * 16) = frag_ld_perm(Qh, LDP, 16 * (wid >> 1) + fc, 32 * (wid & 1), fq);
        if (tid < 64) { float* gv = (float*)(rec + HR_VEC); gv[64 + tid] = Av[tid]; } }
}

struct SsdLds { static constexpr int CS = 0, BS = CS + 64 * LDP2 * 2, BT = BS + 64 * LDP2 * 2, XS = BT + 128 * LDP * 2, VT = XS + 64 * LDP2 * 2  , VH = VT + 2 * 64 * LDP * 2, PS = VH + 2 * 64 * LDP * 2  ,
    DT = PS + 67 * 384 * 2  , GV = DT + 512, END = GV + 512; };
constexpr int SSD_NPIECE = 67 * 48;
struct SsRaw { u32x4 raw[7]; float psmv;
    __device__ __forceinline__ void load(const Params& p, int t, int tid) { const int b = t / (NCHUNK * 2), c = (t >> 1) % NCHUNK, gg = t & 1, t0 = 64 * c - 48;
        const bf16_t* projb = (const bf16_t*)(p.ws + WS_PROJ) + (size_t)(b * TP) * NBIG;
#pragma unroll
        for (int k = 0; k < 7; ++k) { const int id = min(tid + 512 * k, SSD_NPIECE - 1), row = id / 48, seg = id % 48, tt = t0 - 3 + row;
            const u32x4 v = *(const u32x4*)(projb + (size_t)max(tt, 0) * NBIG + PC_CXBC + (seg >> 4) * 256 + gg * 128 + (seg & 15) * 8);
            raw[k] = tt >= 0 ? v : (u32x4){0u, 0u, 0u, 0u}; }
        psmv = ((const float*)(p.ws + WS_PSM))[(size_t)(b * TP + max(t0 + (tid & 63), 0)) * NSM + 8 + gg * 2 + ((tid >> 6) & 1)]; }
};
__device__ void ssd_pre_unit(const Params& p, int layer, int t_this, int t_next, SsRaw& RR, LAS unsigned char* lds) {
    const int b = t_this / (NCHUNK * 2), c = (t_this >> 1) % NCHUNK, gg = t_this & 1;
    const int tid = opaque_tid(), wid = tid >> 6, lane = tid & 63, fq = lane >> 4, fc = lane & 15;
    LAS bf16_t* Cs = (LAS bf16_t*)(lds + SsdLds::CS); LAS bf16_t* Bs = (LAS bf16_t*)(lds + SsdLds::BS); LAS bf16_t* BT = (LAS bf16_t*)(lds + SsdLds::BT); LAS bf16_t* Xs = (LAS bf16_t*)(lds + SsdLds::XS);
    LAS bf16_t* VT = (LAS bf16_t*)(lds + SsdLds::VT); LAS bf16_t* VH = (LAS bf16_t*)(lds + SsdLds::VH); LAS bf16_t* Ps = (LAS bf16_t*)(lds + SsdLds::PS); LAS bf16_t* RawT = Ps;
    LAS float* DTv = (LAS float*)(lds + SsdLds::DT); LAS float* Gv = (LAS float*)(lds + SsdLds::GV);
    const bf16_t* projb = (const bf16_t*)(p.ws + WS_PROJ) + (size_t)(b * TP) * NBIG; const float* psmb = (const float*)(p.ws + WS_PSM) + (size_t)(b * TP) * NSM;
    const float* cw = p.ssd_conv_w + (size_t)layer * 4 * 768; const float* cb = p.ssd_conv_b + (size_t)layer * 768;
    constexpr float L2E = 1.4426950408889634f;
    const int hh = wid >> 2, ws = wid & 3;
    const int i0 = c == 0 ? 48 : 0, t0 = 64 * c - 48;
    unsigned char* rec = rec_ssd(p, b, c, gg);
    const float psmv = RR.psmv;
    lds_barrier();
    if (wid < 2) { const int hd = gg * 2 + wid;
        float dt = softplus_f(psmv + p.ssd_dt_bias[layer * 4 + hd]); dt = lane >= i0 ? dt : 0.f;
        float G = -dt * __expf(p.ssd_a_log[layer * 4 + hd]) * L2E;
#pragma unroll
        for (int o = 1; o < 64; o <<= 1) { const float t = lane_up(G, o, lane); if (lane >= o) G += t; }
        DTv[wid * 64 + lane] = dt; Gv[wid * 64 + lane] = G; }
#pragma unroll
    for (int k = 0; k < 7; ++k) { const int id = tid + 512 * k; if (id < SSD_NPIECE) *(LAS u32x4*)(RawT + (id / 48) * 384 + (id % 48) * 8) = RR.raw[k]; }
    if (t_next >= 0) RR.load(p, t_next, tid);
    lds_barrier();
#pragma unroll 1
    for (int n = 0; n < 3; ++n) { const int e = tid + 512 * n, ch = e % 384, tr = e / 384, part = ch >> 7, j = ch & 127, chf = part * 256 + gg * 128 + j;
        const float w0 = cw[chf], w1 = cw[768 + chf], w2 = cw[2 * 768 + chf], w3 = cw[3 * 768 + chf], bias = cb[chf];
#pragma unroll
        for (int hf = 0; hf < 2; ++hf) { const int ib = 16 * tr + 8 * hf; float a[8], rw[11];
#pragma unroll
            for (int ii = 0; ii < 11; ++ii) rw[ii] = bf2f(RawT[(ib + ii) * 384 + ch]);
#pragma unroll
            for (int ii = 0; ii < 8; ++ii) { a[ii] = silu_f(bias + w0 * rw[ii] + w1 * rw[ii + 1] + w2 * rw[ii + 2] + w3 * rw[ii + 3]); if (ib + ii < i0) a[ii] = 0.f; }
            if (part == 0) { const int h2 = j >> 6, d = j & 63; const float gl = Gv[h2 * 64 + 63]; float xh[8];
#pragma unroll
                for (int ii = 0; ii < 8; ++ii) { const int i = ib + ii; Xs[i * LDP2 + j] = f2bf(a[ii]); a[ii] *= DTv[h2 * 64 + i]; xh[ii] = a[ii] * fexp2(gl - Gv[h2 * 64 + i]); }
                *(LAS u32x4*)(VT + (h2 * 64 + d) * LDP + ib) = pack_bf8(a); *(LAS u32x4*)(VH + (h2 * 64 + d) * LDP + ib) = pack_bf8(xh); }
            else if (part == 1) {
#pragma unroll
                for (int ii = 0; ii < 8; ++ii) Bs[(ib + ii) * LDP2 + j] = f2bf(a[ii]);
                *(LAS u32x4*)(BT + j * LDP + ib) = pack_bf8(a); }
            else {
#pragma unroll
                for (int ii = 0; ii < 8; ++ii) Cs[(ib + ii) * LDP2 + j] = f2bf(a[ii]); } } }
    lds_barrier();
#pragma unroll
    for (int tt = 0; tt < 2; ++tt) { const int t = wid * 2 + tt, I = t >> 2, J = t & 3; f32x4 acc = (f32x4){0.f, 0.f, 0.f, 0.f};
        if (J <= I) {
#pragma unroll
            for (int s = 0; s < 4; ++s) acc = mfma16(frag_ld(Bs, LDP2, 16 * J + fc, 32 * s + 8 * fq), frag_ld(Cs, LDP2, 16 * I + fc, 32 * s + 8 * fq), acc); }
        const int i = 16 * I + fc;
#pragma unroll
        for (int h2 = 0; h2 < 2; ++h2) { f32x4 pv; const float gi = Gv[h2 * 64 + i];
#pragma unroll
            for (int r = 0; r < 4; ++r) { const int j = 16 * J + 4 * fq + r; pv[r] = (j <= i && j >= i0) ? acc[r] * fexp2(gi - Gv[h2 * 64 + j]) : 0.f; }
            st_bf4(Ps + (h2 * 64 + i) * LDP + 16 * J + 4 * fq, pv); } }
    lds_barrier();
    { bf16x8 bv[2], bh[2]; unsigned char* hrec = rec + SS_HEAD + (size_t)hh * 24576; const float dsk = p.ssd_d[layer * 4 + gg * 2 + hh];
#pragma unroll
        for (int s = 0; s < 2; ++s) { bv[s] = frag_ld(VT, LDP, hh * 64 + 16 * ws + fc, 32 * s + 8 * fq); bh[s] = frag_ld(VH, LDP, hh * 64 + 16 * ws + fc, 32 * s + 8 * fq); }
#pragma unroll
        for (int mi = 0; mi < 4; ++mi) { f32x4 o1 = (f32x4){0.f, 0.f, 0.f, 0.f};
#pragma unroll
            for (int s = 0; s < 2; ++s) o1 = mfma16(frag_ld(Ps, LDP, hh * 64 + 16 * mi + fc, 32 * s + 8 * fq), bv[s], o1);
#pragma unroll
            for (int r = 0; r < 4; ++r) o1[r] += dsk * bf2f(Xs[(16 * mi + 4 * fq + r) * LDP2 + hh * 64 + 16 * ws + fc]);
            st_acc_bf4(hrec + ((size_t)(ws * 4 + mi) * 64 + lane) * 8, o1); }
#pragma unroll
        for (int m = 0; m < 8; ++m) { f32x4 d = (f32x4){0.f, 0.f, 0.f, 0.f};
#pragma unroll
            for (int s = 0; s < 2; ++s) d = mfma16(frag_ld(BT, LDP, 16 * m + fc, 32 * s + 8 * fq), bh[s], d);
            st_acc_bf4(hrec + 8192 + ((size_t)(ws * 8 + m) * 64 + lane) * 8, d); }
#pragma unroll
        for (int x = 0; x < 2; ++x) { const int sl = wid * 2 + x; *(bf16x8*)(rec + SS_QF + ((size_t)sl * 64 + lane) * 16) = frag_ld_perm(Cs, LDP2, 16 * (sl >> 2) + fc, 32 * (sl & 3), fq); }
        if (tid < 128) { float* gv = (float*)(rec + SS_VEC + (size_t)(tid >> 6) * 512); gv[tid & 63] = fexp2(Gv[tid]); if ((tid & 63) == 0) gv[64] = fexp2(Gv[(tid >> 6) * 64 + 63]); } }
}

struct GdLds { static constexpr int QF = 0, KF = 16384, VF = 32768, QN = 49152, KN = QN + 64 * LDP * 2, KNT = KN + 64 * LDP * 2, NM = KNT + 64 * LDP * 2, QK = NM + 64 * LDP * 2, WT = QK + 64 * LDP * 2,
    MD = WT + 64 * LDP * 2  , TD = MD + 4096  , GV = TD + 2048, BV = GV + 256, RAW = BV + 256, END = RAW + 67 * 192 * 2; };
struct GdRaw { Raw192<67> q;
    __device__ __forceinline__ void load(const Params& p, int v, int tid) { int b, c, h; unit_bch(v, b, c, h); const int t0 = 64 * c - 48;
        q.load((const bf16_t*)(p.ws + WS_PROJ) + (size_t)(b * TP) * NBIG, t0 - 3, PC_BQKV + h * 64, PC_BQKV + 256 + h * 64, PC_BQKV + 512 + h * 64, tid);
        const float* ps = (const float*)(p.ws + WS_PSM) + (size_t)(b * TP + max(t0 + (tid & 63), 0)) * NSM; q.sv[0] = ps[h]; q.sv[1] = ps[4 + h]; }
};
__device__ void gdn_pre_unit(const Params& p, int layer, int v_this, int v_next, GdRaw& RR, LAS unsigned char* lds) {
    int b, c, hu; unit_bch(v_this, b, c, hu);
    const int tid = opaque_tid(), wid = tid >> 6, lane = tid & 63, fq = lane >> 4, fc = lane & 15;
    LAS float* Qf = (LAS float*)(lds + GdLds::QF); LAS float* Kf = (LAS float*)(lds + GdLds::KF); LAS float* Vf = (LAS float*)(lds + GdLds::VF);
    LAS bf16_t* Qn = (LAS bf16_t*)(lds + GdLds::QN); LAS bf16_t* Kn = (LAS bf16_t*)(lds + GdLds::KN); LAS bf16_t* KnT = (LAS bf16_t*)(lds + GdLds::KNT);
    LAS bf16_t* NM = (LAS bf16_t*)(lds + GdLds::NM); LAS bf16_t* QK = (LAS bf16_t*)(lds + GdLds::QK); LAS bf16_t* Wt = (LAS bf16_t*)(lds + GdLds::WT);
    LAS float* MD = (LAS float*)(lds + GdLds::MD); LAS bf16_t* TD = (LAS bf16_t*)(lds + GdLds::TD); LAS float* Gv = (LAS float*)(lds + GdLds::GV); LAS float* Bv = (LAS float*)(lds + GdLds::BV);
    LAS bf16_t* RawT = (LAS bf16_t*)(lds + GdLds::RAW);
    const float* cw = p.gdn_conv_w + (size_t)layer * 4 * 768;
    unsigned char* gd = rec_gdn(p, b, c, hu);
    constexpr float L2E = 1.4426950408889634f;
    const int i0 = c == 0 ? 48 : 0;
    const float sva = RR.q.sv[0], svb = RR.q.sv[1];
    lds_barrier();
    RR.q.to_lds(RawT, tid);
    if (v_next >= 0) RR.load(p, v_next, tid);
    lds_barrier();
    if (wid == 0) {
        float g = -__expf(p.gdn_a_log[layer * 4 + hu]) * softplus_f(sva + p.gdn_dt_bias[layer * 4 + hu]) * L2E, be = sigmoid_f(svb); if (lane < i0) { g = 0.f; be = 0.f; }
#pragma unroll
        for (int o = 1; o < 64; o <<= 1) { const float t = lane_up(g, o, lane); if (lane >= o) g += t; }
        Gv[lane] = g; Bv[lane] = be; }
#pragma unroll
    for (int n_ = 0; n_ < 3; ++n_) { const int e = tid + 512 * n_; const int ch = e % 192, tr = e / 192, part = ch >> 6, d = ch & 63, chf = part * 256 + hu * 64 + d;
        const float w0 = cw[chf], w1 = cw[768 + chf], w2 = cw[2 * 768 + chf], w3 = cw[3 * 768 + chf];
        float raw[11];
#pragma unroll
        for (int ii = 0; ii < 11; ++ii) raw[ii] = bf2f(RawT[(8 * tr + ii) * 192 + ch]);
        LAS float* dst = part == 0 ? Qf : part == 1 ? Kf : Vf;
#pragma unroll
        for (int ii = 0; ii < 8; ++ii) { const int i = 8 * tr + ii;
            float a = silu_f(w0 * raw[ii] + w1 * raw[ii + 1] + w2 * raw[ii + 2] + w3 * raw[ii + 3]); if (i < i0) a = 0.f;
            dst[i * 64 + d] = a; } }
    lds_barrier();
    { const int ri = tid >> 3, sg = tid & 7; float q[8], k[8], sq = 0.f, sk = 0.f;
#pragma unroll
        for (int x = 0; x < 8; ++x) { q[x] = Qf[ri * 64 + sg * 8 + x]; k[x] = Kf[ri * 64 + sg * 8 + x]; sq += q[x] * q[x]; sk += k[x] * k[x]; }
        sq = sum8(sq); sk = sum8(sk);
        const float rq = rsqrtf(sq + EPSF) * 0.125f, rk = rsqrtf(sk + EPSF);
#pragma unroll
        for (int x = 0; x < 8; ++x) { q[x] *= rq; k[x] *= rk; Kf[ri * 64 + sg * 8 + x] = k[x]; KnT[(sg * 8 + x) * LDP + ri] = f2bf(k[x]); }
        *(LAS u32x4*)(Qn + ri * LDP + sg * 8) = pack_bf8(q); *(LAS u32x4*)(Kn + ri * LDP + sg * 8) = pack_bf8(k); }
    lds_barrier();
#pragma unroll
    for (int tt = 0; tt < 2; ++tt) { const int t = wid * 2 + tt, I = t >> 2, J = t & 3; f32x4 a1 = (f32x4){0.f, 0.f, 0.f, 0.f}, a2 = (f32x4){0.f, 0.f, 0.f, 0.f};
        if (J <= I) {
#pragma unroll
            for (int s = 0; s < 2; ++s) { const bf16x8 kj = frag_ld(Kn, LDP, 16 * J + fc, 32 * s + 8 * fq); a1 = mfma16(kj, frag_ld(Kn, LDP, 16 * I + fc, 32 * s + 8 * fq), a1); a2 = mfma16(kj, frag_ld(Qn, LDP, 16 * I + fc, 32 * s + 8 * fq), a2); } }
        const int i = 16 * I + fc; const float gi = Gv[i], bi = Bv[i]; f32x4 nm, qk;
#pragma unroll
        for (int r = 0; r < 4; ++r) { const int j = 16 * J + 4 * fq + r; const float dec = j <= i ? fexp2(gi - Gv[j]) : 0.f; const float mm = j < i ? a1[r] * dec * bi : 0.f; nm[r] = -mm; qk[r] = a2[r] * dec;
            if (J == I) MD[(I * 16 + fc) * 16 + 4 * fq + r] = mm; }
        st_bf4(NM + i * LDP + 16 * J + 4 * fq, nm); st_bf4(QK + i * LDP + 16 * J + 4 * fq, qk); }
    lds_barrier();
    if (wid == 0) { const int I = fq, cc = fc; float x[16];
#pragma unroll
        for (int i = 0; i < 16; ++i) { float acc = (i == cc) ? 1.0f : 0.0f;
#pragma unroll
            for (int j = 0; j < i; ++j) acc -= MD[(I * 16 + i) * 16 + j] * x[j];
            x[i] = acc; TD[(I * 16 + i) * 16 + cc] = f2bf(acc); } }
    lds_barrier();
    const int isW = wid >> 2, ws = wid & 3, colx = 16 * ws + fc;
    const LAS float* rhs = isW ? Kf : Vf;
    f32x4 X[4];
    const f32x4 zero4 = (f32x4){0.f, 0.f, 0.f, 0.f};
#pragma unroll
    for (int I = 0; I < 4; ++I) { f32x4 acc;
#pragma unroll
        for (int r = 0; r < 4; ++r) { const int j = 16 * I + 4 * fq + r; const float sc = Bv[j] * (isW ? fexp2(Gv[j]) : 1.0f); acc[r] = sc * rhs[j * 64 + colx]; }
        if (I >= 1) acc = mfma16(frag_ld_perm(NM, LDP, 16 * I + fc, 0, fq), pack_acc2(X[0], I > 1 ? X[1] : zero4), acc);
        if (I == 3) acc = mfma16(frag_ld_perm(NM, LDP, 48 + fc, 32, fq), pack_acc2(X[2], zero4), acc);
        const bf16x4 tlo = *(const LAS bf16x4*)(TD + (I * 16 + fc) * 16 + 4 * fq); const bf16x4 z4 = (bf16x4){0, 0, 0, 0};
        X[I] = mfma16(__builtin_shufflevector(tlo, z4, 0, 1, 2, 3, 4, 5, 6, 7), pack_acc2(acc, zero4), zero4); }
    if (!isW) {
#pragma unroll
        for (int m = 0; m < 4; ++m) st_acc_bf4(gd + GD_U + ((size_t)(ws * 4 + m) * 64 + lane) * 8, X[m]); }
    else {
#pragma unroll
        for (int m = 0; m < 4; ++m)
#pragma unroll
            for (int r = 0; r < 4; ++r) Wt[(16 * m + 4 * fq + r) * LDP + colx] = f2bf(-X[m][r]); }
    lds_barrier();
    { const int tsel = wid >> 1; const LAS bf16_t* tile = tsel == 0 ? Wt : tsel == 1 ? Qn : tsel == 2 ? QK : KnT; unsigned char* dst = gd + (tsel == 0 ? GD_W : tsel == 1 ? GD_Q : tsel == 2 ? GD_P : GD_K);
#pragma unroll
        for (int x = 0; x < 4; ++x) { const int sl = (wid & 1) * 4 + x, m = sl >> 1, s = sl & 1; bf16x8 f = frag_ld_perm(tile, LDP, 16 * m + fc, 32 * s, fq);
            if (tsel == 1) { const float eg = fexp2(Gv[16 * m + fc]); const float sc[8] = {eg, eg, eg, eg, eg, eg, eg, eg}; f = frag_scale(f, sc); }
            if (tsel == 3) { float sc[8];
#pragma unroll
                for (int e = 0; e < 8; ++e) sc[e] = fexp2(Gv[63] - Gv[32 * s + 16 * (e >> 2) + 4 * fq + (e & 3)]);
                f = frag_scale(f, sc); }
            *(bf16x8*)(dst + ((size_t)sl * 64 + lane) * 16) = f; } }
    if (tid == 0) { float* gv = (float*)(gd + GD_VEC); gv[128] = fexp2(Gv[63]); }
}

template <int MIX> struct SeqRegs {
    static constexpr int DK = MIX == 2 ? 128 : 64, NT = DK / 16;
    u32x2 oi[4]; u32x2 ds[MIX == 1 ? 1 : NT]; f32x4 eg[MIX == 2 ? 4 : 1]; f32x4 al[MIX == 0 ? 4 : 1];
    __device__ __forceinline__ void load(const Params& p, int b, int c, int hd, int ws, int lane, int fq) {
        const unsigned char* base = MIX == 2 ? rec_ssd(p, b, c, hd >> 1) : MIX == 0 ? rec_hgrn(p, b, c, hd) : MIX == 1 ? rec_gdn(p, b, c, hd) : rec_ret(p, b, c, hd);
        const unsigned char* o = MIX == 2 ? base + SS_HEAD + (size_t)(hd & 1) * 24576 : MIX == 1 ? base + GD_U : base + HR_OI;
        const unsigned char* d = MIX == 2 ? o + 8192 : base + HR_DS; const float* gv = (const float*)(MIX == 2 ? base + SS_VEC + (size_t)(hd & 1) * 512 : MIX == 1 ? base + GD_VEC : base + HR_VEC);
#pragma unroll
        for (int mi = 0; mi < 4; ++mi) { oi[mi] = *(const u32x2*)(o + ((size_t)(ws * 4 + mi) * 64 + lane) * 8); if (MIX == 2) eg[mi] = *(const f32x4*)(gv + 16 * mi + 4 * fq); }
        if (MIX != 1) {
#pragma unroll
            for (int m = 0; m < NT; ++m) ds[m] = *(const u32x2*)(d + ((size_t)(ws * NT + m) * 64 + lane) * 8); }
#pragma unroll
        for (int m = 0; m < (MIX == 0 ? 4 : 1); ++m) al[m] = MIX == 0 ? *(const f32x4*)(gv + 64 + 16 * m + 4 * fq) : (f32x4){gv[MIX == 1 ? 128 : 64], 0.f, 0.f, 0.f};
    }
};
__device__ __forceinline__ f32x4 unpack_acc(const u32x2& w) { return (f32x4){__uint_as_float(w.x << 16), __uint_as_float(w.x & 0xffff0000u), __uint_as_float(w.y << 16), __uint_as_float(w.y & 0xffff0000u)}; }
template <int MIX>
__device__ void seq_item(const Params& p, int layer, int b_in, int hd_in, LAS unsigned char* lds) {
    constexpr int DK = MIX == 2 ? 128 : 64, NT = DK / 16, NS = DK / 32;
    constexpr int NFS = MIX == 2 ? 16 : MIX == 1 ? 32 : 8, FPW = NFS / 2;
    constexpr int YC = MIX == 0 ? 0 : MIX == 1 ? 256 : MIX == 2 ? 512 : 768;
    const int b = __builtin_amdgcn_readfirstlane(b_in), hd = __builtin_amdgcn_readfirstlane(hd_in);
    const int tid = opaque_tid(), wid = __builtin_amdgcn_readfirstlane(tid >> 6), lane = tid & 63, fq = lane >> 4, fc = lane & 15;
    const int ws = wid & 3; const bool cw = wid < 4, lw = wid == 4 || wid == 5, sw = wid >= 6;
    const int fs0 = (wid & 1) * FPW;
    LAS unsigned char* FS = lds;
    LAS float* Os = (LAS float*)(lds + 65536);
    bf16_t* yb = (bf16_t*)(p.ws + WS_Y) + (size_t)(b * TP) * DM + YC + hd * 64;
    auto store_rows = [&](int c) {
        const int i0 = c == 0 ? 48 : 0, t0 = 64 * c - 48, ri = (wid - 6) * 32 + (lane >> 1), hf = lane & 1; const LAS float* src = Os + (c & 1) * 64 * OSP + ri * OSP + hf * 32;
        float o[32];
#pragma unroll
        for (int k4 = 0; k4 < 8; ++k4) { const f32x4 v = *(const LAS f32x4*)(src + 4 * k4); o[4 * k4] = v[0]; o[4 * k4 + 1] = v[1]; o[4 * k4 + 2] = v[2]; o[4 * k4 + 3] = v[3]; }
        if (ri >= i0) { u32x4* dst = (u32x4*)(yb + (size_t)(t0 + ri) * DM + hf * 32);
#pragma unroll
            for (int k8 = 0; k8 < 4; ++k8) dst[k8] = pack_bf8(o + 8 * k8); } };
    auto fbase = [&](int c) -> const unsigned char* { return MIX == 2 ? rec_ssd(p, b, c, hd >> 1) + SS_QF : MIX == 1 ? rec_gdn(p, b, c, hd) + GD_W : (MIX == 0 ? rec_hgrn(p, b, c, hd) : rec_ret(p, b, c, hd)) + HR_QF; };
    f32x4 S[NT];
#pragma unroll
    for (int m = 0; m < NT; ++m) S[m] = (f32x4){0.f, 0.f, 0.f, 0.f};
    const f32x4 zero4 = (f32x4){0.f, 0.f, 0.f, 0.f};
    SeqRegs<MIX> R0, R1; bf16x8 fr[FPW];
    if (cw) { R0.load(p, b, 0, hd, ws, lane, fq); R1.load(p, b, 1, hd, ws, lane, fq); }
    else if (lw) { const unsigned char* f0 = fbase(0); const unsigned char* f1 = fbase(1);
#pragma unroll
        for (int x = 0; x < FPW; ++x) fr[x] = *(const bf16x8*)(f0 + ((size_t)(fs0 + x) * 64 + lane) * 16);
#pragma unroll
        for (int x = 0; x < FPW; ++x) *(LAS bf16x8*)(FS + ((size_t)(fs0 + x) * 64 + lane) * 16) = fr[x];
#pragma unroll
        for (int x = 0; x < FPW; ++x) fr[x] = *(const bf16x8*)(f1 + ((size_t)(fs0 + x) * 64 + lane) * 16); }
    lds_barrier();
    if (cw) {
        auto step = [&](const int c, SeqRegs<MIX>& R) __attribute__((always_inline)) {
            LAS float* Ob = Os + (c & 1) * 64 * OSP + 16 * ws + fc;
            const LAS unsigned char* Fc = FS + (size_t)((c & 1) * NFS) * 1024 + lane * 16;

            bf16x8 Sb[NS];
#pragma unroll
            for (int s = 0; s < NS; ++s) Sb[s] = pack_acc2(S[2 * s], S[2 * s + 1]);
            if (MIX == 1) {
                bf16x8 ub[2]; f32x4 u[4];
#pragma unroll
                for (int m = 0; m < 4; ++m) { u[m] = unpack_acc(R.oi[m]);
#pragma unroll
                    for (int s = 0; s < 2; ++s) u[m] = mfma16(*(const LAS bf16x8*)(Fc + (m * 2 + s) * 1024), Sb[s], u[m]); }
#pragma unroll
                for (int s = 0; s < 2; ++s) ub[s] = pack_acc2(u[2 * s], u[2 * s + 1]);
#pragma unroll
                for (int mi = 0; mi < 4; ++mi) { f32x4 o = zero4;
#pragma unroll
                    for (int s = 0; s < 2; ++s) { o = mfma16(*(const LAS bf16x8*)(Fc + (16 + mi * 2 + s) * 1024), ub[s], o); o = mfma16(*(const LAS bf16x8*)(Fc + (8 + mi * 2 + s) * 1024), Sb[s], o); }
#pragma unroll
                    for (int r = 0; r < 4; ++r) Ob[(16 * mi + 4 * fq + r) * OSP] = o[r]; }
                const float al = R.al[0][0];
#pragma unroll
                for (int m = 0; m < 4; ++m) { S[m] = S[m] * al;
#pragma unroll
                    for (int s = 0; s < 2; ++s) S[m] = mfma16(*(const LAS bf16x8*)(Fc + (24 + m * 2 + s) * 1024), ub[s], S[m]); }
            } else {
#pragma unroll
                for (int mi = 0; mi < 4; ++mi) { f32x4 o2 = zero4;
#pragma unroll
                    for (int s = 0; s < NS; ++s) o2 = mfma16(*(const LAS bf16x8*)(Fc + (mi * NS + s) * 1024), Sb[s], o2);
                    const f32x4 o1 = unpack_acc(R.oi[mi]);
#pragma unroll
                    for (int r = 0; r < 4; ++r) Ob[(16 * mi + 4 * fq + r) * OSP] = o1[r] + (MIX == 2 ? R.eg[MIX == 2 ? mi : 0][r] : 1.0f) * o2[r]; }
#pragma unroll
                for (int m = 0; m < NT; ++m) { const f32x4 d = unpack_acc(R.ds[MIX == 1 ? 0 : m]);
#pragma unroll
                    for (int r = 0; r < 4; ++r) S[m][r] = (MIX == 0 ? R.al[MIX == 0 ? (m & 3) : 0][r] : R.al[0][0]) * S[m][r] + d[r]; }
            }
            R.load(p, b, min(c + 2, NCHUNK - 1), hd, ws, lane, fq);
            lds_barrier();
        };
        for (int c = 0; c < NCHUNK; c += 2) { step(c, R0); if (c + 1 < NCHUNK) step(c + 1, R1); }
    } else if (lw) {
        for (int c = 0; c < NCHUNK; ++c) {
            const unsigned char* f2 = fbase(min(c + 2, NCHUNK - 1));
#pragma unroll
            for (int x = 0; x < FPW; ++x) *(LAS bf16x8*)(FS + ((size_t)(((c + 1) & 1) * NFS + fs0 + x) * 64 + lane) * 16) = fr[x];
#pragma unroll
            for (int x = 0; x < FPW; ++x) fr[x] = *(const bf16x8*)(f2 + ((size_t)(fs0 + x) * 64 + lane) * 16);
            lds_barrier(); }
    } else {
        for (int c = 0; c < NCHUNK; ++c) { if (c > 0) store_rows(c - 1); lds_barrier(); }
        store_rows(NCHUNK - 1);
    }
    if (cw) { float* so = p.out + (MIX == 0 ? O_HGRN_P : MIX == 1 ? O_GDN_P : MIX == 2 ? O_SSD_P : O_RET_P) + (((size_t)layer * NB + b) * 4 + hd) * (DK * 64);
#pragma unroll
        for (int m = 0; m < NT; ++m)
#pragma unroll
            for (int r = 0; r < 4; ++r) so[(16 * m + 4 * fq + r) * 64 + 16 * ws + fc] = S[m][r]; }
    if (MIX == 1 || (MIX == 2 && (hd & 1) == 0)) { const bf16_t* projb = (const bf16_t*)(p.ws + WS_PROJ) + (size_t)(b * TP) * NBIG;
        float* co = p.out + (MIX == 1 ? O_GCONV_P : O_SCONV_P) + ((size_t)layer * NB + b) * 3 * 768; constexpr int NC = MIX == 1 ? 192 : 384;
        for (int e = tid; e < 3 * NC; e += 512) { const int r = e / NC, ch = e % NC, chf = MIX == 1 ? (ch >> 6) * 256 + hd * 64 + (ch & 63) : (ch >> 7) * 256 + (hd >> 1) * 128 + (ch & 127);
            co[r * 768 + chf] = bf2f(projb[(size_t)(TP - 3 + r) * NBIG + (MIX == 1 ? PC_BQKV : PC_CXBC) + chf]); } }
}

__device__ void ph_post(const Params& p_in, int layer, int blk, int nblk) {
    Params p = p_in; asm volatile("" : "+s"(p.ws), "+s"(p.out));
    const int tid = opaque_tid(), wid = tid >> 6, lane = tid & 63;
    const bf16_t* proj = (const bf16_t*)(p.ws + WS_PROJ); bf16_t* y = (bf16_t*)(p.ws + WS_Y);
    for (int t = blk * 8 + wid; t < MP * 2; t += nblk * 8) { const int row = t >> 1, half = t & 1, ch = half * 512 + lane * 8;
        const int kind = half * 2 + (lane >> 5), cl = (lane & 31) * 8;
        const u32x4 ow = *(const u32x4*)(y + (size_t)row * DM + ch);
        const u32x4 zw = *(const u32x4*)(proj + (size_t)row * NBIG + (kind == 0 ? PC_AZ : kind == 1 ? PC_BZ : kind == 2 ? PC_CZ : PC_DZ) + cl);
        const float* nwp = (kind == 0 ? p.hgrn_norm_w : kind == 1 ? p.gdn_norm_w : kind == 2 ? p.ssd_norm_w : p.ret_norm_w) + layer * 256 + cl;
        const f32x4 w0 = *(const f32x4*)nwp, w1 = *(const f32x4*)(nwp + 4);
        float o[8], z[8]; unpack_bf8(ow, o); unpack_bf8(zw, z);
        const float nw[8] = {w0[0], w0[1], w0[2], w0[3], w1[0], w1[1], w1[2], w1[3]};
        if (kind == 2) {
            float q = 0.f;
#pragma unroll
            for (int k = 0; k < 8; ++k) { o[k] *= silu_f(z[k]); q += o[k] * o[k]; }
            q = sum16(q);
            const float rstd = rsqrtf(q * (1.0f / 128.0f) + EPSF);
#pragma unroll
            for (int k = 0; k < 8; ++k) o[k] *= rstd * nw[k];
        } else if (kind == 3) {
            const float* nbp = p.ret_norm_b + layer * 256 + cl; const f32x4 b0 = *(const f32x4*)nbp, b1 = *(const f32x4*)(nbp + 4); const float nb[8] = {b0[0], b0[1], b0[2], b0[3], b1[0], b1[1], b1[2], b1[3]};
            float s = 0.f;
#pragma unroll
            for (int k = 0; k < 8; ++k) s += o[k];
            s = sum8(s); const float mu = s * (1.0f / 64.0f); float q = 0.f;
#pragma unroll
            for (int k = 0; k < 8; ++k) { o[k] -= mu; q += o[k] * o[k]; }
            q = sum8(q); const float rstd = rsqrtf(q * (1.0f / 64.0f) + EPSF);
#pragma unroll
            for (int k = 0; k < 8; ++k) o[k] = (o[k] * rstd * nw[k] + nb[k]) * silu_f(z[k]);
        } else {
            float q = 0.f;
#pragma unroll
            for (int k = 0; k < 8; ++k) q += o[k] * o[k];
            q = sum8(q); const float rstd = rsqrtf(q * (1.0f / 64.0f) + EPSF);
#pragma unroll
            for (int k = 0; k < 8; ++k) o[k] = o[k] * rstd * nw[k] * silu_f(z[k]);
        }
        *(u32x4*)(y + (size_t)row * DM + ch) = pack_bf8(o);
    }
}

constexpr int N_MU = 14;
__device__ void ph_pre(const Params& p_in, int layer, LAS unsigned char* lds_in, int blk, int nblk) {
    Params p = p_in; asm volatile("" : "+s"(p.ws), "+s"(p.out));
    LAS unsigned char* lds = lds_in; asm volatile("" : "+s"(lds));
    const int tid = opaque_tid();
    convert_weights(p, layer + 1 < DEPTH ? layer + 1 : -1, layer, (LAS float*)lds, tid, blk, nblk);
    { GdRaw R; int v = blk; if (v < NB * NCHUNK * 4) R.load(p, v, tid);
        for (; v < NB * NCHUNK * 4; v += nblk) gdn_pre_unit(p, layer, v, v + nblk < NB * NCHUNK * 4 ? v + nblk : -1, R, lds); }
    { SsRaw R; int t = (blk + 224) % nblk; if (t < NB * NCHUNK * 2) R.load(p, t, tid);
        for (; t < NB * NCHUNK * 2; t += nblk) ssd_pre_unit(p, layer, t, t + nblk < NB * NCHUNK * 2 ? t + nblk : -1, R, lds); }
    { HgRaw R; int v = (blk + 192) % nblk; if (v < NB * NCHUNK * 4) R.load(p, v, tid);
        for (; v < NB * NCHUNK * 4; v += nblk) hgrn_pre_unit(p, layer, v, v + nblk < NB * NCHUNK * 4 ? v + nblk : -1, R, lds); }
    { RetRaw R; int v = (blk + 160) % nblk; if (v < NB * NCHUNK * 4) R.load(p, v, tid);
        for (; v < NB * NCHUNK * 4; v += nblk) ret_pre_unit(p, layer, v, v + nblk < NB * NCHUNK * 4 ? v + nblk : -1, R, lds); }
}
__device__ void ph_seq(const Params& p_in, int layer, LAS unsigned char* lds_in, int blk, int nblk) {
    Params p = p_in; asm volatile("" : "+s"(p.ws), "+s"(p.out));
    LAS unsigned char* lds = lds_in; asm volatile("" : "+s"(lds));
    LAS float* L = (LAS float*)lds;
    if (blk < 128) { const int b = blk >> 4, k = blk & 15;
#ifndef REP_SQ
#define REP_SQ 1
#endif
        for (int rep = 0; rep < REP_SQ; ++rep)
        if (k < 4) seq_item<2>(p, layer, b, k, lds); else if (k < 8) seq_item<1>(p, layer, b, k - 4, lds); else if (k < 12) seq_item<0>(p, layer, b, k - 8, lds); else seq_item<3>(p, layer, b, k - 12, lds); }
    else for (int d = blk - 128; d < DECB * N_MU; d += nblk - 128) { const int s = NB + d / N_MU, mu = d % N_MU;
#ifndef REP_DEC2
#define REP_DEC2 1
#endif
        for (int rep = 0; rep < REP_DEC2; ++rep)
        if (mu < 4) mixer_item<0>(p, layer, s, mu, L); else if (mu < 8) mixer_item<1>(p, layer, s, mu - 4, L); else if (mu < 10) mixer_item<2>(p, layer, s, mu - 8, L); else mixer_item<3>(p, layer, s, mu - 10, L); }
}

__device__ void ph_final(const Params& p_in, int blk, int nblk) {
    Params p = p_in; asm volatile("" : "+s"(p.ws), "+s"(p.out));

    const int tid = opaque_tid(), wid = tid >> 6, lane = tid & 63;
    const float* h = (const float*)(p.ws + WS_H);
    for (int row = blk * 8 + wid; row < MROWS; row += nblk * 8) {
        float* dst;
        if (row < MP) { const int b = row / TP, t = row % TP; if (t < NMETA) continue; dst = p.out + O_YP + ((size_t)b * SEQ + (t - NMETA)) * DM; } else dst = p.out + O_YS + (size_t)(row - MP) * DM;
        f32x4 v[4]; float ss = 0.f;
#pragma unroll
        for (int j = 0; j < 4; ++j) { v[j] = *(const f32x4*)(h + (size_t)row * DM + j * 256 + lane * 4); ss += v[j][0] * v[j][0] + v[j][1] * v[j][1] + v[j][2] * v[j][2] + v[j][3] * v[j][3]; }
        const float r = rsqrtf(wave_sum(ss, lane) * (1.0f / DM) + EPSF);
#pragma unroll
        for (int j = 0; j < 4; ++j) { const f32x4 w = *(const f32x4*)(p.final_norm_w + j * 256 + lane * 4); *(f32x4*)(dst + j * 256 + lane * 4) = v[j] * r * w; }
    }
}

constexpr int LDS_STAGE = 160 * 1024 - 256;
constexpr int LDS_BYTES = LDS_STAGE + 16;
static_assert(MixLds::END * 4 <= LDS_STAGE && RetLds::END <= LDS_STAGE && SsdLds::END <= LDS_STAGE && 2 * 64 * LDP * 2 <= SsdLds::DT - SsdLds::PS && HgLds::END <= LDS_STAGE && GdLds::END <= LDS_STAGE && pg8::STAGE_BYTES <= LDS_STAGE && 65536 + 2 * 64 * OSP * 4 <= LDS_STAGE, "LDS carve");

__global__ void __launch_bounds__(512, 2) k_mega(Params p) {
    extern __shared__ __attribute__((aligned(16))) unsigned char smem[];
    LAS unsigned char* lds = (LAS unsigned char*)smem;
    const int blk = blockIdx.x, nblk = gridDim.x;
    volatile LAS unsigned* xbw = (volatile LAS unsigned*)(lds + LDS_STAGE);
    if (threadIdx.x < 4) xbw[threadIdx.x] = 0u;
    __syncthreads();
    XcdBarrier xb = xcd_barrier_post((unsigned*)(p.ws + WS_BAR), xbw);
#ifndef REP_PREP
#define REP_PREP 1
#endif
#ifndef REP_ROWNORM
#define REP_ROWNORM 1
#endif
#ifndef REP_GEMMIN
#define REP_GEMMIN 1
#endif
#ifndef REP_GDNPRE
#define REP_GDNPRE 1
#endif
#ifndef REP_MIXER
#define REP_MIXER 1
#endif
    for (int r = 0; r < REP_PREP; ++r) { ph_prep(p, lds, blk, nblk); if (r + 1 < REP_PREP) xcd_barrier(xb); }
    cooperative_groups::this_grid().sync();
    xcd_barrier(xb);
#pragma unroll 1
    for (int l = 0; l < DEPTH; ++l) {
        for (int r = 0; r < REP_ROWNORM; ++r) { ph_rownorm(p, l, blk, nblk); xcd_barrier(xb); }
        for (int r = 0; r < REP_GEMMIN; ++r) { ph_gemm_in(p, l, lds, blk, nblk); xcd_barrier(xb); }
#ifndef REP_A
#define REP_A 1
#define REP_B 1
#endif
        for (int r = 0; r < REP_A; ++r) { ph_pre(p, l, lds, blk, nblk); xcd_barrier(xb); }
        for (int r = 0; r < REP_B; ++r) { ph_seq(p, l, lds, blk, nblk); xcd_barrier(xb); }
        ph_post(p, l, blk, nblk); xcd_barrier(xb);
        ph_gemm_out(p, l, lds, blk, nblk);
        xcd_barrier(xb);
    }
    ph_final(p, blk, nblk);
}

extern "C" void kernel_launch(void* const* d_in, const int* in_sizes, int n_in, void* d_out, int out_size, void* d_ws, size_t ws_size, hipStream_t stream) {
    static int grid = 0;
    if (grid == 0) {
        if (n_in != 27 || (size_t)out_size != O_END || ws_size < WS_END) { fprintf(stderr, "kernel_launch: unexpected shapes: n_in %d out %d (want %zu) ws %zu (want %zu)\n", n_in, out_size, (size_t)O_END, ws_size, (size_t)WS_END); grid = -1; return; }
        if (hipFuncSetAttribute((const void*)k_mega, hipFuncAttributeMaxDynamicSharedMemorySize, LDS_BYTES) != hipSuccess) { fprintf(stderr, "kernel_launch: hipFuncSetAttribute failed\n"); grid = -1; return; }
        int dev = 0, cus = 0, per_cu = 0;
        if (hipGetDevice(&dev) != hipSuccess || hipDeviceGetAttribute(&cus, hipDeviceAttributeMultiprocessorCount, dev) != hipSuccess) { fprintf(stderr, "kernel_launch: device query failed\n"); grid = -1; return; }
        if (hipOccupancyMaxActiveBlocksPerMultiprocessor(&per_cu, (const void*)k_mega, 512, LDS_BYTES) != hipSuccess || per_cu < 1) { fprintf(stderr, "kernel_launch: occupancy query says %d blocks per CU\n", per_cu); grid = -1; return; }
        grid = cus;
    }
    if (grid < 0) return;
    Params p{};
    const float** pp = (const float**)&p;
    for (int i = 0; i < 27; ++i) pp[i] = (const float*)d_in[i];
    p.out = (float*)d_out; p.ws = (unsigned char*)d_ws;
    (void)hipMemsetAsync((unsigned char*)d_ws + WS_BAR, 0, 16384, stream);
    void* args[] = {&p};
    const hipError_t e = hipLaunchCooperativeKernel((const void*)k_mega, dim3(grid), dim3(512), args, LDS_BYTES, stream);
    if (e != hipSuccess) fprintf(stderr, "kernel_launch: cooperative launch failed: %s (grid %d)\n", hipGetErrorString(e), grid);
}
```

Baseline: 2.417 ms.

## Overlap out-projection tail with next rownorm; tweak mixer prologues and triangular solve

The output-projection GEMM now covers only the first 16384 rows. The leftover row tile (decode plus remaining prompt rows) runs on four blocks at the start of the next rownorm or final phase, signalled through flag counters, so it overlaps with normalizing the main rows. The change also swaps division for rcp in sigmoid/silu, hoists conv weights into registers in the SSD and GDN prologues, and spreads the 16x16 triangular inverse across four waves using readlane. It deepens the feature prefetch to three chunks ahead. These edits add flag-synchronisation complexity, a slightly less accurate reciprocal, and extra register pressure.

```diff
diff --git a/kernel.hip b/kernel.hip
--- a/kernel.hip
+++ b/kernel.hip
@@ -63,8 +63,8 @@
 __device__ __forceinline__ float bf2f(bf16_t b) { return __uint_as_float(((unsigned)b) << 16); }
 __device__ __forceinline__ bf16_t f2bf(float f) { unsigned u = __float_as_uint(f); u += 0x7FFFu + ((u >> 16) & 1u); return (bf16_t)(u >> 16); }
 __device__ __forceinline__ unsigned pack_bf2(float lo, float hi) { return (unsigned)f2bf(lo) | ((unsigned)f2bf(hi) << 16); }
-__device__ __forceinline__ float sigmoid_f(float x) { return 1.0f / (1.0f + __expf(-x)); }
-__device__ __forceinline__ float silu_f(float x) { return x / (1.0f + __expf(-x)); }
+__device__ __forceinline__ float sigmoid_f(float x) { return __builtin_amdgcn_rcpf(1.0f + __expf(-x)); }
+__device__ __forceinline__ float silu_f(float x) { return x * __builtin_amdgcn_rcpf(1.0f + __expf(-x)); }
 __device__ __forceinline__ float softplus_f(float x) { return x > 20.0f ? x : log1pf(__expf(x)); }
 __device__ __forceinline__ void lds_barrier() { asm volatile("s_waitcnt lgkmcnt(0)" ::: "memory"); __builtin_amdgcn_s_barrier(); asm volatile("" ::: "memory"); }
 __device__ __forceinline__ int opaque_tid() { int t = threadIdx.x; asm volatile("" : "+v"(t)); return t; }
@@ -139,6 +139,16 @@
     __syncthreads();
 }
 
+constexpr int FLAG_WORD0 = 3600;
+__device__ __forceinline__ void flag_publish(unsigned* flag) {
+    asm volatile("s_waitcnt vmcnt(0)" ::: "memory"); __syncthreads();
+    if (threadIdx.x == 0) { __builtin_amdgcn_fence(__ATOMIC_RELEASE, "agent"); asm volatile("s_waitcnt vmcnt(0)" ::: "memory"); (void)xb_add(flag, 1u); }
+}
+__device__ __forceinline__ void flag_wait(unsigned* flag, unsigned target, unsigned* bar) {
+    if (threadIdx.x == 0) { XB_SPIN(xb_ld(flag) < target, bar); __builtin_amdgcn_fence(__ATOMIC_ACQUIRE, "agent"); asm volatile("s_waitcnt vmcnt(0)" ::: "memory"); }
+    __syncthreads();
+}
+
 namespace pg8 {
 constexpr int BM = 256, BK = 64, HALF = 128, HTB = HALF * BK * 2, STAGE_BYTES = 8 * HTB, NXCD = 8, WGM = 8;
 __host__ __device__ __forceinline__ int lds_byte(int r, int c) { const int st = (r >> 4) * 2 + (c >> 5), rr = r & 15, cc = c & 31, ob = rr * 64 + cc * 2; return st * 1024 + (ob ^ (((ob >> 9) & 1) << 5)); }
@@ -160,6 +170,11 @@
 };
 typedef float f32x2_t __attribute__((ext_vector_type(2)));
 typedef __bf16 bf16x2n_t __attribute__((ext_vector_type(2)));
+struct OneUnit { int pm, pn;
+    __device__ __forceinline__ bool next(int i, Unit& u) const { if (i) return false; u.pm = pm; u.pn = pn; return true; }
+    __device__ __forceinline__ void a_ready(const Unit&) const {}
+    __device__ __forceinline__ void done(const Unit&) const {}
+};
 __device__ __forceinline__ unsigned cvt_pk_bf16(float lo, float hi) { const f32x2_t f = {lo, hi}; return __builtin_bit_cast(unsigned, __builtin_convertvector(f, bf16x2n_t)); }
 
 struct EpiProj {
@@ -339,13 +354,28 @@
         *(f32x4*)(h + (size_t)row * DM + c4) = *(const f32x4*)(src + c4); }
 }
 
-__device__ void ph_rownorm(const Params& p_in, int layer, int blk, int nblk) {
+constexpr int MMAIN = 16384;
+__device__ __forceinline__ void out_tail(const Params& p, int layer, LAS unsigned char* lds, int blk) {
+    pg8::Gemm g{(const bf16_t*)(p.ws + WS_Y), (const bf16_t*)(p.ws + WS_WOUTT), MROWS, DM, DM};
+    pg8::OneUnit S{MMAIN / 256, blk};
+    pg8::EpiResid E{(float*)(p.ws + WS_H), DM};
+    pg8::gemm_phase<pg8::EpiResid, pg8::OneUnit>(lds, g, S, E);
+    flag_publish((unsigned*)(p.ws + WS_BAR) + FLAG_WORD0 + 2 * layer);
+}
+__device__ void ph_rownorm(const Params& p_in, int layer, LAS unsigned char* lds_in, int blk, int nblk) {
     Params p = p_in; asm volatile("" : "+s"(p.ws), "+s"(p.out));
+    LAS unsigned char* lds = lds_in; asm volatile("" : "+s"(lds));
+    const bool has_tail = layer > 0;
+    if (has_tail && blk < 4) out_tail(p, layer - 1, lds, blk);
 
     const int tid = opaque_tid(), wid = tid >> 6, lane = tid & 63;
     const float* h = (const float*)(p.ws + WS_H); bf16_t* hb = (bf16_t*)(p.ws + WS_HB); float* rs = (float*)(p.ws + WS_RS); float* psm = (float*)(p.ws + WS_PSM);
     const float* wsm = (const float*)(p.ws + WS_WSM) + (size_t)layer * NSM * DM;
-    for (int row = blk * 8 + wid; row < MROWS; row += nblk * 8) {
+    for (int pass = 0; pass < 2; ++pass) {
+    if (pass == 1 && has_tail) flag_wait((unsigned*)(p.ws + WS_BAR) + FLAG_WORD0 + 2 * (layer - 1), 4u, (unsigned*)(p.ws + WS_BAR));
+    const int nb0 = has_tail ? nblk - 4 : nblk, b0 = has_tail ? blk - 4 : blk;
+    const int r_lo = pass == 0 ? (b0 >= 0 ? b0 * 8 + wid : MMAIN) : MMAIN + blk * 8 + wid, r_hi = pass == 0 ? MMAIN : MROWS, r_st = (pass == 0 ? nb0 : nblk) * 8;
+    for (int row = r_lo; row < r_hi; row += r_st) {
         f32x4 v[4]; float ss = 0.f;
 #pragma unroll
         for (int j = 0; j < 4; ++j) { v[j] = *(const f32x4*)(h + (size_t)row * DM + j * 256 + lane * 4); ss += v[j][0] * v[j][0] + v[j][1] * v[j][1] + v[j][2] * v[j][2] + v[j][3] * v[j][3]; }
@@ -360,6 +390,7 @@
         if (lane < NSM) psm[(size_t)row * NSM + lane] = mine;
         if (lane == 0) rs[row] = r;
     }
+    }
 }
 
 __device__ void ph_gemm_in(const Params& p_in, int layer, LAS unsigned char* lds_in, int blk, int nblk) {
@@ -375,8 +406,8 @@
     Params p = p_in; asm volatile("" : "+s"(p.ws), "+s"(p.out));
     LAS unsigned char* lds = lds_in; asm volatile("" : "+s"(lds));
 
-    pg8::Gemm g{(const bf16_t*)(p.ws + WS_Y), (const bf16_t*)(p.ws + WS_WOUTT), MROWS, DM, DM};
-    pg8::StaticOrder S; S.init(MROWS, DM, nblk, blk);
+    pg8::Gemm g{(const bf16_t*)(p.ws + WS_Y), (const bf16_t*)(p.ws + WS_WOUTT), MMAIN, DM, DM};
+    pg8::StaticOrder S; S.init(MMAIN, DM, nblk, blk);
     pg8::EpiResid E{(float*)(p.ws + WS_H), DM};
     pg8::gemm_phase<pg8::EpiResid, pg8::StaticOrder>(lds, g, S, E);
 }
@@ -741,6 +772,12 @@
     const int i0 = c == 0 ? 48 : 0, t0 = 64 * c - 48;
     unsigned char* rec = rec_ssd(p, b, c, gg);
     const float psmv = RR.psmv;
+    float cwr[3][5];
+#pragma unroll
+    for (int n = 0; n < 3; ++n) { const int ch = (tid + 512 * n) % 384, chf = (ch >> 7) * 256 + gg * 128 + (ch & 127);
+#pragma unroll
+        for (int j = 0; j < 4; ++j) cwr[n][j] = cw[j * 768 + chf];
+        cwr[n][4] = cb[chf]; }
     lds_barrier();
     if (wid < 2) { const int hd = gg * 2 + wid;
         float dt = softplus_f(psmv + p.ssd_dt_bias[layer * 4 + hd]); dt = lane >= i0 ? dt : 0.f;
@@ -752,9 +789,9 @@
     for (int k = 0; k < 7; ++k) { const int id = tid + 512 * k; if (id < SSD_NPIECE) *(LAS u32x4*)(RawT + (id / 48) * 384 + (id % 48) * 8) = RR.raw[k]; }
     if (t_next >= 0) RR.load(p, t_next, tid);
     lds_barrier();
-#pragma unroll 1
-    for (int n = 0; n < 3; ++n) { const int e = tid + 512 * n, ch = e % 384, tr = e / 384, part = ch >> 7, j = ch & 127, chf = part * 256 + gg * 128 + j;
-        const float w0 = cw[chf], w1 = cw[768 + chf], w2 = cw[2 * 768 + chf], w3 = cw[3 * 768 + chf], bias = cb[chf];
+#pragma unroll
+    for (int n = 0; n < 3; ++n) { const int e = tid + 512 * n, ch = e % 384, tr = e / 384, part = ch >> 7, j = ch & 127;
+        const float w0 = cwr[n][0], w1 = cwr[n][1], w2 = cwr[n][2], w3 = cwr[n][3], bias = cwr[n][4];
 #pragma unroll
         for (int hf = 0; hf < 2; ++hf) { const int ib = 16 * tr + 8 * hf; float a[8], rw[11];
 #pragma unroll
@@ -825,6 +862,11 @@
     constexpr float L2E = 1.4426950408889634f;
     const int i0 = c == 0 ? 48 : 0;
     const float sva = RR.q.sv[0], svb = RR.q.sv[1];
+    float cwr[3][4];
+#pragma unroll
+    for (int n_ = 0; n_ < 3; ++n_) { const int ch = (tid + 512 * n_) % 192, chf = (ch >> 6) * 256 + hu * 64 + (ch & 63);
+#pragma unroll
+        for (int j = 0; j < 4; ++j) cwr[n_][j] = cw[j * 768 + chf]; }
     lds_barrier();
     RR.q.to_lds(RawT, tid);
     if (v_next >= 0) RR.load(p, v_next, tid);
@@ -836,7 +878,7 @@
         Gv[lane] = g; Bv[lane] = be; }
 #pragma unroll
     for (int n_ = 0; n_ < 3; ++n_) { const int e = tid + 512 * n_; const int ch = e % 192, tr = e / 192, part = ch >> 6, d = ch & 63, chf = part * 256 + hu * 64 + d;
-        const float w0 = cw[chf], w1 = cw[768 + chf], w2 = cw[2 * 768 + chf], w3 = cw[3 * 768 + chf];
+        const float w0 = cwr[n_][0], w1 = cwr[n_][1], w2 = cwr[n_][2], w3 = cwr[n_][3];
         float raw[11];
 #pragma unroll
         for (int ii = 0; ii < 11; ++ii) raw[ii] = bf2f(RawT[(8 * tr + ii) * 192 + ch]);
@@ -866,12 +908,18 @@
             if (J == I) MD[(I * 16 + fc) * 16 + 4 * fq + r] = mm; }
         st_bf4(NM + i * LDP + 16 * J + 4 * fq, nm); st_bf4(QK + i * LDP + 16 * J + 4 * fq, qk); }
     lds_barrier();
-    if (wid == 0) { const int I = fq, cc = fc; float x[16];
-#pragma unroll
-        for (int i = 0; i < 16; ++i) { float acc = (i == cc) ? 1.0f : 0.0f;
-#pragma unroll
-            for (int j = 0; j < i; ++j) acc -= MD[(I * 16 + i) * 16 + j] * x[j];
-            x[i] = acc; TD[(I * 16 + i) * 16 + cc] = f2bf(acc); } }
+    if (wid < 4) { const int I = wid, cc = lane & 15; float mrow[16], x[16];
+#pragma unroll
+        for (int i = 0; i < 16; ++i) mrow[i] = MD[(I * 16 + i) * 16 + cc];
+#pragma unroll
+        for (int i = 0; i < 16; ++i) x[i] = (i == cc) ? 1.0f : 0.0f;
+#pragma unroll
+        for (int j = 0; j < 16; ++j) {
+#pragma unroll
+            for (int i = j + 1; i < 16; ++i) x[i] -= __int_as_float(__builtin_amdgcn_readlane(__float_as_int(mrow[i]), j)) * x[j]; }
+        if (lane < 16) {
+#pragma unroll
+            for (int i = 0; i < 16; ++i) TD[(I * 16 + i) * 16 + cc] = f2bf(x[i]); } }
     lds_barrier();
     const int isW = wid >> 2, ws = wid & 3, colx = 16 * ws + fc;
     const LAS float* rhs = isW ? Kf : Vf;
@@ -948,15 +996,17 @@
 #pragma unroll
     for (int m = 0; m < NT; ++m) S[m] = (f32x4){0.f, 0.f, 0.f, 0.f};
     const f32x4 zero4 = (f32x4){0.f, 0.f, 0.f, 0.f};
-    SeqRegs<MIX> R0, R1; bf16x8 fr[FPW];
+    SeqRegs<MIX> R0, R1; bf16x8 fr[FPW], fr2[FPW];
     if (cw) { R0.load(p, b, 0, hd, ws, lane, fq); R1.load(p, b, 1, hd, ws, lane, fq); }
-    else if (lw) { const unsigned char* f0 = fbase(0); const unsigned char* f1 = fbase(1);
-#pragma unroll
-        for (int x = 0; x < FPW; ++x) fr[x] = *(const bf16x8*)(f0 + ((size_t)(fs0 + x) * 64 + lane) * 16);
-#pragma unroll
-        for (int x = 0; x < FPW; ++x) *(LAS bf16x8*)(FS + ((size_t)(fs0 + x) * 64 + lane) * 16) = fr[x];
-#pragma unroll
-        for (int x = 0; x < FPW; ++x) fr[x] = *(const bf16x8*)(f1 + ((size_t)(fs0 + x) * 64 + lane) * 16); }
+    else if (lw) { const unsigned char* f0 = fbase(0); const unsigned char* f1 = fbase(1); const unsigned char* f2 = fbase(2);
+#pragma unroll
+        for (int x = 0; x < FPW; ++x) fr2[x] = *(const bf16x8*)(f0 + ((size_t)(fs0 + x) * 64 + lane) * 16);
+#pragma unroll
+        for (int x = 0; x < FPW; ++x) fr[x] = *(const bf16x8*)(f1 + ((size_t)(fs0 + x) * 64 + lane) * 16);
+#pragma unroll
+        for (int x = 0; x < FPW; ++x) *(LAS bf16x8*)(FS + ((size_t)(fs0 + x) * 64 + lane) * 16) = fr2[x];
+#pragma unroll
+        for (int x = 0; x < FPW; ++x) fr2[x] = *(const bf16x8*)(f2 + ((size_t)(fs0 + x) * 64 + lane) * 16); }
     lds_barrier();
     if (cw) {
         auto step = [&](const int c, SeqRegs<MIX>& R) __attribute__((always_inline)) {
@@ -1003,13 +1053,14 @@
         };
         for (int c = 0; c < NCHUNK; c += 2) { step(c, R0); if (c + 1 < NCHUNK) step(c + 1, R1); }
     } else if (lw) {
-        for (int c = 0; c < NCHUNK; ++c) {
-            const unsigned char* f2 = fbase(min(c + 2, NCHUNK - 1));
-#pragma unroll
-            for (int x = 0; x < FPW; ++x) *(LAS bf16x8*)(FS + ((size_t)(((c + 1) & 1) * NFS + fs0 + x) * 64 + lane) * 16) = fr[x];
-#pragma unroll
-            for (int x = 0; x < FPW; ++x) fr[x] = *(const bf16x8*)(f2 + ((size_t)(fs0 + x) * 64 + lane) * 16);
-            lds_barrier(); }
+        auto lstep = [&](const int c, bf16x8 (&f)[FPW]) __attribute__((always_inline)) {
+            const unsigned char* f3 = fbase(min(c + 3, NCHUNK - 1));
+#pragma unroll
+            for (int x = 0; x < FPW; ++x) *(LAS bf16x8*)(FS + ((size_t)(((c + 1) & 1) * NFS + fs0 + x) * 64 + lane) * 16) = f[x];
+#pragma unroll
+            for (int x = 0; x < FPW; ++x) f[x] = *(const bf16x8*)(f3 + ((size_t)(fs0 + x) * 64 + lane) * 16);
+            lds_barrier(); };
+        for (int c = 0; c < NCHUNK; c += 2) { lstep(c, fr); if (c + 1 < NCHUNK) lstep(c + 1, fr2); }
     } else {
         for (int c = 0; c < NCHUNK; ++c) { if (c > 0) store_rows(c - 1); lds_barrier(); }
         store_rows(NCHUNK - 1);
@@ -1101,12 +1152,17 @@
         if (mu < 4) mixer_item<0>(p, layer, s, mu, L); else if (mu < 8) mixer_item<1>(p, layer, s, mu - 4, L); else if (mu < 10) mixer_item<2>(p, layer, s, mu - 8, L); else mixer_item<3>(p, layer, s, mu - 10, L); }
 }
 
-__device__ void ph_final(const Params& p_in, int blk, int nblk) {
+__device__ void ph_final(const Params& p_in, LAS unsigned char* lds_in, int blk, int nblk) {
     Params p = p_in; asm volatile("" : "+s"(p.ws), "+s"(p.out));
+    LAS unsigned char* lds = lds_in; asm volatile("" : "+s"(lds));
+    if (blk < 4) out_tail(p, DEPTH - 1, lds, blk);
 
     const int tid = opaque_tid(), wid = tid >> 6, lane = tid & 63;
     const float* h = (const float*)(p.ws + WS_H);
-    for (int row = blk * 8 + wid; row < MROWS; row += nblk * 8) {
+    for (int pass = 0; pass < 2; ++pass) {
+    if (pass == 1) flag_wait((unsigned*)(p.ws + WS_BAR) + FLAG_WORD0 + 2 * (DEPTH - 1), 4u, (unsigned*)(p.ws + WS_BAR));
+    const int r_lo = pass == 0 ? (blk >= 4 ? (blk - 4) * 8 + wid : MMAIN) : MMAIN + blk * 8 + wid, r_hi = pass == 0 ? MMAIN : MROWS, r_st = (pass == 0 ? nblk - 4 : nblk) * 8;
+    for (int row = r_lo; row < r_hi; row += r_st) {
         float* dst;
         if (row < MP) { const int b = row / TP, t = row % TP; if (t < NMETA) continue; dst = p.out + O_YP + ((size_t)b * SEQ + (t - NMETA)) * DM; } else dst = p.out + O_YS + (size_t)(row - MP) * DM;
         f32x4 v[4]; float ss = 0.f;
@@ -1115,6 +1171,7 @@
         const float r = rsqrtf(wave_sum(ss, lane) * (1.0f / DM) + EPSF);
 #pragma unroll
         for (int j = 0; j < 4; ++j) { const f32x4 w = *(const f32x4*)(p.final_norm_w + j * 256 + lane * 4); *(f32x4*)(dst + j * 256 + lane * 4) = v[j] * r * w; }
+    }
     }
 }
 
@@ -1150,7 +1207,7 @@
     xcd_barrier(xb);
 #pragma unroll 1
     for (int l = 0; l < DEPTH; ++l) {
-        for (int r = 0; r < REP_ROWNORM; ++r) { ph_rownorm(p, l, blk, nblk); xcd_barrier(xb); }
+        for (int r = 0; r < REP_ROWNORM; ++r) { ph_rownorm(p, l, lds, blk, nblk); xcd_barrier(xb); }
         for (int r = 0; r < REP_GEMMIN; ++r) { ph_gemm_in(p, l, lds, blk, nblk); xcd_barrier(xb); }
 #ifndef REP_A
 #define REP_A 1
@@ -1162,7 +1219,7 @@
         ph_gemm_out(p, l, lds, blk, nblk);
         xcd_barrier(xb);
     }
-    ph_final(p, blk, nblk);
+    ph_final(p, lds, blk, nblk);
 }
 
 extern "C" void kernel_launch(void* const* d_in, const int* in_sizes, int n_in, void* d_out, int out_size, void* d_ws, size_t ws_size, hipStream_t stream) {
```

Measured after the change: 2.311 ms. 1.05x faster.
